# Performance work log

Measured on AMD Instinct MI355X. Metric: run time of the kernel, lower is better.

The kernel has to match this reference:

```python
import math
import jax, jax.numpy as jnp
from jax import lax
import numpy as np

D_MODEL = 2048
BATCH = 4
SEQ = 2048
DEPTH = 4
DEC_BATCH = 2
DEC_SEQ = 16384

GRID_W = 64
NA_HEADS = 16
NA_HEAD_DIM = 64
NA_WIDTH = NA_HEADS * NA_HEAD_DIM
NA_KH_MAX = 8
NA_KW = 16
LRU_WIDTH = 512
LRU_BLOCKS = 8
LRU_BLOCK_DIM = LRU_WIDTH // LRU_BLOCKS
LRU_CONV = 4
LRU_C = 8.0
S5_WIDTH = 512
S5_GROUP = 16
S5_GROUPS = S5_WIDTH // S5_GROUP
S5_STATE = 64
MIX_WIDTH = NA_WIDTH + LRU_WIDTH + S5_WIDTH
IN_WIDTH = 3 * NA_WIDTH + 2 * LRU_WIDTH + S5_WIDTH
D_FF = 4 * D_MODEL
EPS = 1e-6


def _rmsnorm(x, g):
    xf = x.astype(jnp.float32)
    y = xf * lax.rsqrt(jnp.mean(xf * xf, axis=-1, keepdims=True) + EPS)
    return (y * g.astype(jnp.float32)).astype(x.dtype)


def _neighbourhood_attention(q, k, v, rpb):
    b, t, _ = q.shape
    rows = t // GRID_W
    kh = min(NA_KH_MAX, rows)
    shp = (b, rows, GRID_W, NA_HEADS, NA_HEAD_DIM)
    q = q.reshape(shp) * (NA_HEAD_DIM ** -0.5)
    k = k.reshape(shp)
    v = v.reshape(shp)
    cols = np.arange(GRID_W)
    col_start = np.clip(cols - NA_KW // 2, 0, GRID_W - NA_KW)
    col_idx = col_start[:, None] + np.arange(NA_KW)[None, :]
    dc_idx = col_idx - cols[:, None] + (NA_KW - 1)
    bias_cols = rpb[:, :, dc_idx]

    def row_block(r):
        rs = jnp.clip(r - kh // 2, 0, rows - kh)
        k_rows = lax.dynamic_slice_in_dim(k, rs, kh, axis=1)
        v_rows = lax.dynamic_slice_in_dim(v, rs, kh, axis=1)
        k_win = k_rows[:, :, col_idx]
        v_win = v_rows[:, :, col_idx]
        q_r = lax.dynamic_index_in_dim(q, r, axis=1, keepdims=False)
        s = jnp.einsum('bwhd,bawkhd->bwhak', q_r, k_win).astype(jnp.float32)
        dr = rs + jnp.arange(kh) - r + (NA_KH_MAX - 1)
        bias = jnp.take(bias_cols, dr, axis=1)
        s = s + jnp.transpose(bias, (2, 0, 1, 3)).astype(jnp.float32)[None]
        p = jax.nn.softmax(s.reshape(b, GRID_W, NA_HEADS, kh * NA_KW), axis=-1)
        p = p.reshape(b, GRID_W, NA_HEADS, kh, NA_KW).astype(v.dtype)
        return jnp.einsum('bwhak,bawkhd->bwhd', p, v_win)

    out = lax.map(row_block, jnp.arange(rows))
    return jnp.transpose(out, (1, 0, 2, 3, 4)).reshape(b, t, NA_WIDTH)


def _linear_scan(a, u, reverse):
    def combine(e1, e2):
        a1, b1 = e1
        a2, b2 = e2
        return a1 * a2, a2 * b1 + b2
    return lax.associative_scan(combine, (a, u), reverse=reverse, axis=1)[1]


def _rglru_direction(xc, w_a, b_a, w_x, b_x, lam, reverse):
    bsz, t, _ = xc.shape
    xb = xc.reshape(bsz, t, LRU_BLOCKS, LRU_BLOCK_DIM)
    r = jax.nn.sigmoid(jnp.einsum('btnj,njk->btnk', xb, w_a).reshape(bsz, t, LRU_WIDTH) + b_a)
    i = jax.nn.sigmoid(jnp.einsum('btnj,njk->btnk', xb, w_x).reshape(bsz, t, LRU_WIDTH) + b_x)
    log_a = LRU_C * r.astype(jnp.float32) * jax.nn.log_sigmoid(lam.astype(jnp.float32))
    a = jnp.exp(log_a)
    mult = jnp.sqrt(-jnp.expm1(2.0 * log_a))
    u = mult * (i * xc).astype(jnp.float32)
    return _linear_scan(a, u, reverse)


def _rglru_branch(xr, gate, conv_w, conv_b, w_a, b_a, w_x, b_x, lam):
    t = xr.shape[1]
    left = LRU_CONV // 2
    xp = jnp.pad(xr, ((0, 0), (left, LRU_CONV - 1 - left), (0, 0)))
    xc = sum(xp[:, j:j + t] * conv_w[j] for j in range(LRU_CONV)) + conv_b
    h = (_rglru_direction(xc, w_a[0], b_a[0], w_x[0], b_x[0], lam[0], False)
         + _rglru_direction(xc, w_a[1], b_a[1], w_x[1], b_x[1], lam[1], True))
    return h.astype(xr.dtype) * jax.nn.gelu(gate)


def _s5_direction(u, a_re, a_im, log_dt, b_re, b_im, c_re, c_im, reverse):
    f32 = jnp.float32
    a_re = a_re.astype(f32)
    a_im = a_im.astype(f32)
    b_re = b_re.astype(f32)
    b_im = b_im.astype(f32)
    dt = jnp.exp(log_dt.astype(f32))[:, None]
    mag = jnp.exp(a_re * dt)
    lb_re = mag * jnp.cos(a_im * dt)
    lb_im = mag * jnp.sin(a_im * dt)
    den = a_re * a_re + a_im * a_im
    n_re = lb_re - 1.0
    n_im = lb_im
    co_re = (n_re * a_re + n_im * a_im) / den
    co_im = (n_im * a_re - n_re * a_im) / den
    bb_re = co_re[..., None] * b_re - co_im[..., None] * b_im
    bb_im = co_re[..., None] * b_im + co_im[..., None] * b_re
    in_re = jnp.einsum('btgh,gph->btgp', u, bb_re)
    in_im = jnp.einsum('btgh,gph->btgp', u, bb_im)
    ar = jnp.broadcast_to(lb_re, in_re.shape)
    ai = jnp.broadcast_to(lb_im, in_re.shape)

    def combine(e1, e2):
        ar1, ai1, br1, bi1 = e1
        ar2, ai2, br2, bi2 = e2
        return (ar1 * ar2 - ai1 * ai2, ar1 * ai2 + ai1 * ar2,
                ar2 * br1 - ai2 * bi1 + br2, ar2 * bi1 + ai2 * br1 + bi2)

    _, _, s_re, s_im = lax.associative_scan(combine, (ar, ai, in_re, in_im), reverse=reverse, axis=1)
    return (jnp.einsum('btgp,ghp->btgh', s_re, c_re.astype(f32))
            - jnp.einsum('btgp,ghp->btgh', s_im, c_im.astype(f32)))


def _s5_branch(xs, a_re, a_im, log_dt, b_re, b_im, c_re, c_im, d, w_glu, b_glu):
    bsz, t, _ = xs.shape
    xf = xs.astype(jnp.float32)
    u = xf.reshape(bsz, t, S5_GROUPS, S5_GROUP)
    y = (_s5_direction(u, a_re[0], a_im[0], log_dt[0], b_re[0], b_im[0], c_re[0], c_im[0], False)
         + _s5_direction(u, a_re[1], a_im[1], log_dt[1], b_re[1], b_im[1], c_re[1], c_im[1], True))
    y = y.reshape(bsz, t, S5_WIDTH) + d.astype(jnp.float32) * xf
    y = jax.nn.gelu(y).astype(xs.dtype)
    return y * jax.nn.sigmoid(y @ w_glu + b_glu)


def _mixer(h, w_in, na_rpb, lru_conv_w, lru_conv_b, lru_w_a, lru_b_a, lru_w_x, lru_b_x, lru_lambda,
           s5_a_re, s5_a_im, s5_log_dt, s5_b_re, s5_b_im, s5_c_re, s5_c_im, s5_d, s5_w_glu, s5_b_glu,
           g_out, w_out):
    z = h @ w_in
    q, k, v, xr, gate, xs = jnp.split(
        z, [NA_WIDTH, 2 * NA_WIDTH, 3 * NA_WIDTH, 3 * NA_WIDTH + LRU_WIDTH, 3 * NA_WIDTH + 2 * LRU_WIDTH], axis=-1)
    ya = _neighbourhood_attention(q, k, v, na_rpb)
    yb = _rglru_branch(xr, gate, lru_conv_w, lru_conv_b, lru_w_a, lru_b_a, lru_w_x, lru_b_x, lru_lambda)
    yc = _s5_branch(xs, s5_a_re, s5_a_im, s5_log_dt, s5_b_re, s5_b_im, s5_c_re, s5_c_im, s5_d, s5_w_glu, s5_b_glu)
    ga, gb, gc = jnp.split(g_out, [NA_WIDTH, NA_WIDTH + LRU_WIDTH])
    y = jnp.concatenate([_rmsnorm(ya, ga), _rmsnorm(yb, gb), _rmsnorm(yc, gc)], axis=-1)
    return y @ w_out


def _trunk(x, norm_mix_g, w_in, na_rpb, lru_conv_w, lru_conv_b, lru_w_a, lru_b_a, lru_w_x, lru_b_x,
           lru_lambda, s5_a_re, s5_a_im, s5_log_dt, s5_b_re, s5_b_im, s5_c_re, s5_c_im, s5_d, s5_w_glu,
           s5_b_glu, g_out, w_out, norm_mlp_g, w_mlp_up, w_mlp_down, final_g):
    for l in range(DEPTH):
        h = _rmsnorm(x, norm_mix_g[l])
        x = x + _mixer(h, w_in[l], na_rpb[l], lru_conv_w[l], lru_conv_b[l], lru_w_a[l], lru_b_a[l],
                       lru_w_x[l], lru_b_x[l], lru_lambda[l], s5_a_re[l], s5_a_im[l], s5_log_dt[l],
                       s5_b_re[l], s5_b_im[l], s5_c_re[l], s5_c_im[l], s5_d[l], s5_w_glu[l], s5_b_glu[l],
                       g_out[l], w_out[l])
        h = _rmsnorm(x, norm_mlp_g[l])
        x = x + jnp.square(jax.nn.relu(h @ w_mlp_up[l])) @ w_mlp_down[l]
    return _rmsnorm(x, final_g)


def setup_inputs(seed: int = 0) -> dict:
    key = jax.random.key(seed)
    ks = jax.random.split(key, 32)
    f32 = jnp.float32
    L = DEPTH

    def nrm(k, shape, scale):
        return jax.random.normal(k, shape, f32) * scale

    x_prompt = nrm(ks[0], (BATCH, SEQ, D_MODEL), 1.0)
    x_sample = nrm(ks[1], (DEC_BATCH, DEC_SEQ, D_MODEL), 1.0)
    norm_mix_g = 1.0 + nrm(ks[2], (L, D_MODEL), 0.02)
    w_in = nrm(ks[3], (L, D_MODEL, IN_WIDTH), D_MODEL ** -0.5)
    na_rpb = nrm(ks[4], (L, NA_HEADS, 2 * NA_KH_MAX - 1, 2 * NA_KW - 1), 0.1)
    lru_conv_w = nrm(ks[5], (L, LRU_CONV, LRU_WIDTH), LRU_CONV ** -0.5)
    lru_conv_b = nrm(ks[6], (L, LRU_WIDTH), 0.01)
    lru_w_a = nrm(ks[7], (L, 2, LRU_BLOCKS, LRU_BLOCK_DIM, LRU_BLOCK_DIM), LRU_BLOCK_DIM ** -0.5)
    lru_b_a = nrm(ks[8], (L, 2, LRU_WIDTH), 0.01)
    lru_w_x = nrm(ks[9], (L, 2, LRU_BLOCKS, LRU_BLOCK_DIM, LRU_BLOCK_DIM), LRU_BLOCK_DIM ** -0.5)
    lru_b_x = nrm(ks[10], (L, 2, LRU_WIDTH), 0.01)
    a_pow = jax.random.uniform(ks[11], (L, 2, LRU_WIDTH), f32, 0.9, 0.999)
    s_l = a_pow ** (1.0 / LRU_C)
    lru_lambda = jnp.log(s_l) - jnp.log1p(-s_l)
    n_idx = jnp.arange(S5_STATE, dtype=f32)
    s5_a_re = -0.5 + nrm(ks[12], (L, 2, S5_GROUPS, S5_STATE), 0.01)
    s5_a_im = math.pi * n_idx + nrm(ks[13], (L, 2, S5_GROUPS, S5_STATE), 0.01)
    s5_log_dt = jax.random.uniform(ks[14], (L, 2, S5_GROUPS), f32, math.log(1e-3), math.log(1e-1))
    s5_b_re = nrm(ks[15], (L, 2, S5_GROUPS, S5_STATE, S5_GROUP), (2 * S5_GROUP) ** -0.5)
    s5_b_im = nrm(ks[16], (L, 2, S5_GROUPS, S5_STATE, S5_GROUP), (2 * S5_GROUP) ** -0.5)
    s5_c_re = nrm(ks[17], (L, 2, S5_GROUPS, S5_GROUP, S5_STATE), (2 * S5_STATE) ** -0.5)
    s5_c_im = nrm(ks[18], (L, 2, S5_GROUPS, S5_GROUP, S5_STATE), (2 * S5_STATE) ** -0.5)
    s5_d = nrm(ks[19], (L, S5_WIDTH), 1.0)
    s5_w_glu = nrm(ks[20], (L, S5_WIDTH, S5_WIDTH), S5_WIDTH ** -0.5)
    s5_b_glu = nrm(ks[21], (L, S5_WIDTH), 0.01)
    g_out = 1.0 + nrm(ks[22], (L, MIX_WIDTH), 0.02)
    w_out = nrm(ks[23], (L, MIX_WIDTH, D_MODEL), MIX_WIDTH ** -0.5)
    norm_mlp_g = 1.0 + nrm(ks[24], (L, D_MODEL), 0.02)
    w_mlp_up = nrm(ks[25], (L, D_MODEL, D_FF), D_MODEL ** -0.5)
    w_mlp_down = nrm(ks[26], (L, D_FF, D_MODEL), D_FF ** -0.5)
    final_g = 1.0 + nrm(ks[27], (D_MODEL,), 0.02)
    return {'x_prompt': x_prompt, 'x_sample': x_sample, 'norm_mix_g': norm_mix_g, 'w_in': w_in,
            'na_rpb': na_rpb, 'lru_conv_w': lru_conv_w, 'lru_conv_b': lru_conv_b, 'lru_w_a': lru_w_a,
            'lru_b_a': lru_b_a, 'lru_w_x': lru_w_x, 'lru_b_x': lru_b_x, 'lru_lambda': lru_lambda,
            's5_a_re': s5_a_re, 's5_a_im': s5_a_im, 's5_log_dt': s5_log_dt, 's5_b_re': s5_b_re,
            's5_b_im': s5_b_im, 's5_c_re': s5_c_re, 's5_c_im': s5_c_im, 's5_d': s5_d,
            's5_w_glu': s5_w_glu, 's5_b_glu': s5_b_glu, 'g_out': g_out, 'w_out': w_out,
            'norm_mlp_g': norm_mlp_g, 'w_mlp_up': w_mlp_up, 'w_mlp_down': w_mlp_down, 'final_g': final_g}


def reference(x_prompt, x_sample, norm_mix_g, w_in, na_rpb, lru_conv_w, lru_conv_b, lru_w_a, lru_b_a,
              lru_w_x, lru_b_x, lru_lambda, s5_a_re, s5_a_im, s5_log_dt, s5_b_re, s5_b_im, s5_c_re,
              s5_c_im, s5_d, s5_w_glu, s5_b_glu, g_out, w_out, norm_mlp_g, w_mlp_up, w_mlp_down, final_g):
    weights = (norm_mix_g, w_in, na_rpb, lru_conv_w, lru_conv_b, lru_w_a, lru_b_a, lru_w_x, lru_b_x,
               lru_lambda, s5_a_re, s5_a_im, s5_log_dt, s5_b_re, s5_b_im, s5_c_re, s5_c_im, s5_d,
               s5_w_glu, s5_b_glu, g_out, w_out, norm_mlp_g, w_mlp_up, w_mlp_down, final_g)
    y_prompt = _trunk(x_prompt, *weights)
    y_sample = _trunk(x_sample, *weights)
    return (y_prompt, y_sample)
```

## Files before the change

kernel.hip:

```cpp
#include <hip/hip_runtime.h>
#include <cstdio>
#include <cstdint>
namespace pg8 {
#define PG8_LAS __attribute__((address_space(3)))
typedef unsigned short bf16_t;
typedef short bf16x8 __attribute__((ext_vector_type(8)));
typedef float f32x4 __attribute__((ext_vector_type(4)));
typedef unsigned u32x4 __attribute__((ext_vector_type(4)));
constexpr int BM = 256, BK = 64, HALF = 128, HTB = HALF * BK * 2  , STAGE_BYTES = 8 * HTB, NXCD = 8, WGM = 8;

__host__ __device__ __forceinline__ int lds_byte(int r, int c) { const int st = (r >> 4) * 2 + (c >> 5), rr = r & 15, cc = c & 31, ob = rr * 64 + cc * 2; return st * 1024 + (ob ^ (((ob >> 9) & 1) << 5)); }
__host__ __device__ __forceinline__ void stage_rc(int b, int& R, int& C) { const int st = b / 1024, sb = b % 1024, swz = sb ^ (((sb >> 9) & 1) << 5); R = (st >> 1) * 16 + swz / 64; C = (st & 1) * 32 + (swz % 64) / 2; }
__host__ __device__ __forceinline__ int perm32(int rho) { const int n = rho >> 4, i = rho & 15; return 8 * (i >> 2) + 4 * n + (i & 3); }

struct Unit { int pm, pn; };
struct Gemm { const bf16_t* A; const bf16_t* Bt; int M, N, K; };

struct StaticOrder {
    int nM, nN, nwg, G, c;
    __host__ __device__ void init(int M, int N, int G_, int c_) { nM = M / BM; nN = N / BM; nwg = nM * nN; G = G_; c = c_; }
    __host__ __device__ bool next(int i, Unit& u) const {
        const long L = (long)i * G + c; if (L >= nwg) return false;
        int wgid = (int)L; { const int q = nwg / NXCD, r = nwg % NXCD, xcd = wgid % NXCD, off = wgid / NXCD; wgid = (xcd < r ? xcd * (q + 1) : r * (q + 1) + (xcd - r) * q) + off; }
        const int nig = WGM * nN, gid = wgid / nig, fm = gid * WGM, gsz = (nM - fm) < WGM ? (nM - fm) : WGM;
        u.pm = fm + ((wgid % nig) % gsz); u.pn = (wgid % nig) / gsz; return true;
    }
    __device__ __forceinline__ void a_ready(const Unit&) const {}
    __device__ __forceinline__ void done(const Unit&) const {}
};
__device__ __forceinline__ unsigned cvt_pk_bf16(float lo, float hi) { unsigned r; asm volatile("v_cvt_pk_bf16_f32 %0, %1, %2" : "=v"(r) : "v"(lo), "v"(hi)); return r; }
template <int ACT> struct EpiBf16 {
    static constexpr bool PERM = true, AFTER_DRAIN = false, HAS_PRE = true;
    bf16_t* O; int ldc; const unsigned long long* SS; PG8_LAS float* tbl;
    template <class Sched> __device__ __forceinline__ void pre_all(const Sched& S, int tid) const {
        unsigned long long v[12]; Unit u;
#pragma unroll
        for (int i = 0; i < 12; ++i) { v[i] = 0ull; if (S.next(i, u)) v[i] = SS[u.pm * BM + (tid & 255)]; }
#pragma unroll
        for (int i = 0; i < 12; ++i) if (tid < 256 && S.next(i, u)) tbl[i * 256 + tid] = 1.f / sqrtf((float)v[i] * (1.f / 1048576.f / 2048.f) + 1e-6f);
    }
    __device__ __forceinline__ void operator()(const f32x4 (&acc)[2][2][4][2], const Unit& u, int wr, int wc, int fr, int fq, int slot) const {
        const int row0 = u.pm * BM + wr * 64 + fr; const int col0 = u.pn * BM + wc * 64 + 8 * fq;
        const unsigned ta = (unsigned)(size_t)(tbl + slot * 256 + wr * 64 + fr);
        float rs[2][4];
#pragma unroll
        for (int ai = 0; ai < 2; ++ai)
#pragma unroll
            for (int m = 0; m < 4; ++m) asm volatile("ds_read_b32 %0, %1 offset:%2" : "=v"(rs[ai][m]) : "v"(ta), "i"((ai * HALF + m * 16) * 4));
        asm volatile("s_waitcnt lgkmcnt(0)" : "+v"(rs[0][0]), "+v"(rs[0][1]), "+v"(rs[0][2]), "+v"(rs[0][3]), "+v"(rs[1][0]), "+v"(rs[1][1]), "+v"(rs[1][2]), "+v"(rs[1][3]));
#pragma unroll
        for (int ai = 0; ai < 2; ++ai)
#pragma unroll
            for (int m = 0; m < 4; ++m) { bf16_t* rowp = O + (size_t)(row0 + ai * HALF + m * 16) * ldc + col0; const float r = rs[ai][m];
#pragma unroll
                for (int bj = 0; bj < 2; ++bj) { f32x4 v0 = acc[ai][bj][m][0] * r, v1 = acc[ai][bj][m][1] * r;
                    if (ACT == 1) {
#pragma unroll
                        for (int j = 0; j < 4; ++j) { const float a = fmaxf(v0[j], 0.f), b = fmaxf(v1[j], 0.f); v0[j] = a * a; v1[j] = b * b; } }
                    u32x4 w; w.x = cvt_pk_bf16(v0[0], v0[1]); w.y = cvt_pk_bf16(v0[2], v0[3]); w.z = cvt_pk_bf16(v1[0], v1[1]); w.w = cvt_pk_bf16(v1[2], v1[3]);
                    *(u32x4*)(rowp + bj * 32) = w; } }
    }
};
struct EpiResid {
    static constexpr bool PERM = true, AFTER_DRAIN = false, HAS_PRE = false;
    const float* Xin0; const float* Xin1; int split; float* Xout; int ldc; bf16_t* XB; unsigned long long* SS;
    __device__ __forceinline__ void operator()(const f32x4 (&acc)[2][2][4][2], const Unit& u, int wr, int wc, int fr, int fq, int) const {
        const int row0 = u.pm * BM + wr * 64 + fr, col0 = u.pn * BM + wc * 64 + 8 * fq;
        const float* Xin = (u.pm * BM < split) ? Xin0 : Xin1 - (size_t)split * ldc;
#pragma unroll
        for (int am = 0; am < 4; ++am) { const int ai = am >> 1, m0 = (am & 1) * 2;
            f32x4 xf[2][2][2]; u32x4 xr[2][2];
            if (Xin0) {
#pragma unroll
                for (int mm = 0; mm < 2; ++mm) { const size_t ro = (size_t)(row0 + ai * HALF + (m0 + mm) * 16) * ldc + col0;
#pragma unroll
                    for (int bj = 0; bj < 2; ++bj) { xf[mm][bj][0] = *(const f32x4*)(Xin + ro + bj * 32); xf[mm][bj][1] = *(const f32x4*)(Xin + ro + bj * 32 + 4); } }
            } else {
#pragma unroll
                for (int mm = 0; mm < 2; ++mm)
#pragma unroll
                    for (int bj = 0; bj < 2; ++bj) xr[mm][bj] = *(const u32x4*)(XB + (size_t)(row0 + ai * HALF + (m0 + mm) * 16) * ldc + col0 + bj * 32);
            }
            asm volatile("" ::: "memory");
#pragma unroll
            for (int mm = 0; mm < 2; ++mm) { const int m = m0 + mm; const int row = row0 + ai * HALF + m * 16; const size_t ro = (size_t)row * ldc + col0; float ss = 0.f;
#pragma unroll
                for (int bj = 0; bj < 2; ++bj) { f32x4 x0, x1;
                    if (Xin0) { x0 = xf[mm][bj][0]; x1 = xf[mm][bj][1]; }
                    else { const u32x4 w = xr[mm][bj];
                        x0 = (f32x4){__uint_as_float(w.x << 16), __uint_as_float(w.x & 0xffff0000u), __uint_as_float(w.y << 16), __uint_as_float(w.y & 0xffff0000u)};
                        x1 = (f32x4){__uint_as_float(w.z << 16), __uint_as_float(w.z & 0xffff0000u), __uint_as_float(w.w << 16), __uint_as_float(w.w & 0xffff0000u)}; }
                    x0 = x0 + acc[ai][bj][m][0]; x1 = x1 + acc[ai][bj][m][1];
                    if (Xout) { *(f32x4*)(Xout + ro + bj * 32) = x0; *(f32x4*)(Xout + ro + bj * 32 + 4) = x1; }
                    else { u32x4 w; w.x = cvt_pk_bf16(x0[0], x0[1]); w.y = cvt_pk_bf16(x0[2], x0[3]); w.z = cvt_pk_bf16(x1[0], x1[1]); w.w = cvt_pk_bf16(x1[2], x1[3]); *(u32x4*)(XB + ro + bj * 32) = w;
#pragma unroll
                        for (int j = 0; j < 4; ++j) { const float lo = __uint_as_float(w[j] << 16), hi = __uint_as_float(w[j] & 0xffff0000u); ss += lo * lo + hi * hi; } } }
                if (!Xout) { ss += __shfl_xor(ss, 16); ss += __shfl_xor(ss, 32); if (fq == 0) atomicAdd(SS + row, (unsigned long long)(ss * 1048576.f + 0.5f)); } }
            asm volatile("" ::: "memory");
        }
    }
};
struct EpiGlu {
    static constexpr bool PERM = true, AFTER_DRAIN = false, HAS_PRE = false;
    const bf16_t* YG; bf16_t* Y; const float* bias; int ldy; int ycol0;
    __device__ __forceinline__ void operator()(const f32x4 (&acc)[2][2][4][2], const Unit& u, int wr, int wc, int fr, int fq, int) const {
        const int row0 = u.pm * BM + wr * 64 + fr; const int col0 = u.pn * BM + wc * 64 + 8 * fq;
        f32x4 bb[2][2];
#pragma unroll
        for (int bj = 0; bj < 2; ++bj) { bb[bj][0] = *(const f32x4*)(bias + col0 + bj * 32); bb[bj][1] = *(const f32x4*)(bias + col0 + bj * 32 + 4); }
#pragma unroll
        for (int ai = 0; ai < 2; ++ai) {
            u32x4 gl[4][2];
#pragma unroll
            for (int m = 0; m < 4; ++m)
#pragma unroll
                for (int bj = 0; bj < 2; ++bj) gl[m][bj] = *(const u32x4*)(YG + (size_t)(row0 + ai * HALF + m * 16) * 512 + col0 + bj * 32);
            asm volatile("" ::: "memory");
#pragma unroll
            for (int m = 0; m < 4; ++m) { const int row = row0 + ai * HALF + m * 16;
#pragma unroll
                for (int bj = 0; bj < 2; ++bj) { const int col = col0 + bj * 32; const u32x4 g = gl[m][bj];
                    const f32x4 v0 = acc[ai][bj][m][0] + bb[bj][0], v1 = acc[ai][bj][m][1] + bb[bj][1];
                    float o[8];
#pragma unroll
                    for (int j = 0; j < 4; ++j) { const unsigned gw0 = g[j >> 1], gw1 = g[2 + (j >> 1)];
                        const float y0 = __uint_as_float((j & 1) ? (gw0 & 0xffff0000u) : (gw0 << 16)), y1 = __uint_as_float((j & 1) ? (gw1 & 0xffff0000u) : (gw1 << 16));
                        o[j] = y0 * __builtin_amdgcn_rcpf(1.f + __expf(-v0[j])); o[4 + j] = y1 * __builtin_amdgcn_rcpf(1.f + __expf(-v1[j])); }
                    u32x4 w; w.x = cvt_pk_bf16(o[0], o[1]); w.y = cvt_pk_bf16(o[2], o[3]); w.z = cvt_pk_bf16(o[4], o[5]); w.w = cvt_pk_bf16(o[6], o[7]);
                    *(u32x4*)(Y + (size_t)row * ldy + ycol0 + col) = w; } }
            asm volatile("" ::: "memory");
        }
    }
};

template <class Epi, class Sched, bool ALIGN_EPI = false, bool SP2 = false>
__device__ __forceinline__ void gemm_phase(PG8_LAS unsigned char* lds, const Gemm g, const Sched& S, const Epi& E) {
    int tid_ = threadIdx.x; asm volatile("" : "+v"(tid_));
    const int tid = tid_, wid = __builtin_amdgcn_readfirstlane(tid >> 6), lane = tid & 63, wr = wid >> 2, wc = wid & 3, fr = lane & 15, fq = lane >> 4;
    const int K = g.K, nt = K / BK;
    unsigned voffA[2], voffB[2];
#pragma unroll
    for (int i = 0; i < 2; ++i) { int R, C; stage_rc(tid * 16 + i * 8192, R, C); const int Rb = Epi::PERM ? (64 * (R >> 5) + perm32(R & 31)) : R;
        voffA[i] = (unsigned)(R * K + C) * 2u; voffB[i] = (unsigned)(Rb * K + C) * 2u; }
    const size_t kstep = (size_t)(BK * 2);
    const size_t hstep = (size_t)HALF * K * 2;
    const size_t hstepB = Epi::PERM ? (size_t)32 * K * 2 : hstep;
    const size_t tstep = 2 * hstep;
    const unsigned ldsw = (unsigned)wid * 1024u;
    const int aoff = lds_byte(wr * 64 + fr, fq * 8), boff = lds_byte(wc * 32 + fr, fq * 8);
#define PG8_SA(b, h) (((b) * 2 + (h)) * HTB)
#define PG8_SB(b, h) ((4 + (b) * 2 + (h)) * HTB)
#define PG8_STAGE(bufoff, gbase, voff) do { _Pragma("unroll") for (int _i = 0; _i < 2; ++_i) \
        __builtin_amdgcn_global_load_lds((const unsigned*)((const char*)(gbase) + (voff)[_i]), (PG8_LAS unsigned*)(lds + (bufoff) + ldsw + _i * 8192), 16, 0, 0); } while (0)
#define PG8_LDA(dst, b, h) do { _Pragma("unroll") for (int m = 0; m < 4; ++m) _Pragma("unroll") for (int k = 0; k < 2; ++k) dst[m][k] = *(const PG8_LAS bf16x8*)(lds + PG8_SA(b, h) + aoff + m * 2048 + k * 1024); } while (0)
#define PG8_LDB(dst, b, h) do { _Pragma("unroll") for (int n = 0; n < 2; ++n) _Pragma("unroll") for (int k = 0; k < 2; ++k) dst[n][k] = *(const PG8_LAS bf16x8*)(lds + PG8_SB(b, h) + boff + n * 2048 + k * 1024); } while (0)
#define PG8_MMA(ai, bj, At, Bt) do { __builtin_amdgcn_s_setprio(1); _Pragma("unroll") for (int m = 0; m < 4; ++m) _Pragma("unroll") for (int n = 0; n < 2; ++n) _Pragma("unroll") for (int k = 0; k < 2; ++k) \
        acc[ai][bj][m][n] = __builtin_amdgcn_mfma_f32_16x16x32_bf16(Bt[n][k], At[m][k], acc[ai][bj][m][n], 0, 0, 0); __builtin_amdgcn_s_setprio(0); } while (0)
#define PG8_WAIT_V(n) asm volatile("s_waitcnt vmcnt(" #n ")" ::: "memory")
#define PG8_WAIT_L(n) asm volatile("s_waitcnt lgkmcnt(" #n ")" ::: "memory")
#define PG8_BAR __builtin_amdgcn_s_barrier()
#define PG8_SCHED __builtin_amdgcn_sched_barrier(0)
    Unit cur, nxt; int ui = 0;
    if (!S.next(0, cur)) return;
    if constexpr (Epi::HAS_PRE) E.pre_all(S, tid);
    f32x4 acc[2][2][4][2];
#pragma unroll
    for (int a = 0; a < 2; ++a)
#pragma unroll
        for (int b = 0; b < 2; ++b)
#pragma unroll
            for (int m = 0; m < 4; ++m)
#pragma unroll
                for (int n = 0; n < 2; ++n) acc[a][b][m][n] = (f32x4){0.f, 0.f, 0.f, 0.f};
    bf16x8 At[4][2], B0[2][2], B1[2][2];
    const char* cA = (const char*)g.A + (size_t)cur.pm * tstep; const char* cB = (const char*)g.Bt + (size_t)cur.pn * tstep;
    S.a_ready(cur);
    if constexpr (SP2) {
        PG8_STAGE(PG8_SB(0, 0), cB, voffB); PG8_STAGE(PG8_SB(0, 1), cB + hstepB, voffB); PG8_STAGE(PG8_SA(0, 0), cA, voffA); PG8_STAGE(PG8_SA(0, 1), cA + hstep, voffA);
        if (wr == 1) PG8_BAR;
        PG8_WAIT_V(2); PG8_BAR;
        PG8_STAGE(PG8_SB(1, 0), cB + kstep, voffB); PG8_STAGE(PG8_SA(1, 0), cA + kstep, voffA); PG8_STAGE(PG8_SB(1, 1), cB + hstepB + kstep, voffB);
        PG8_WAIT_V(6); PG8_BAR;
    } else {
        PG8_STAGE(PG8_SB(0, 0), cB, voffB); PG8_STAGE(PG8_SA(0, 0), cA, voffA); PG8_STAGE(PG8_SB(0, 1), cB + hstepB, voffB); PG8_STAGE(PG8_SA(0, 1), cA + hstep, voffA);
        if (wr == 1) PG8_BAR;
        PG8_WAIT_V(4); PG8_BAR;
        PG8_STAGE(PG8_SB(1, 0), cB + kstep, voffB); PG8_STAGE(PG8_SA(1, 0), cA + kstep, voffA); PG8_STAGE(PG8_SB(1, 1), cB + hstepB + kstep, voffB);
        PG8_WAIT_V(6); PG8_BAR;
    }
    for (;;) {
        const bool has_next = S.next(ui + 1, nxt);
        const char* nA = has_next ? (const char*)g.A + (size_t)nxt.pm * tstep : cA; const char* nB = has_next ? (const char*)g.Bt + (size_t)nxt.pn * tstep : cB;
        for (int t = 0; t < nt; t += 2) {
            const bool last = (t == nt - 2);
            const char* a1 = cA + (size_t)(t + 1) * kstep;
            const char* a2 = last ? nA : cA + (size_t)(t + 2) * kstep; const char* b2 = last ? nB : cB + (size_t)(t + 2) * kstep;
            const char* a3 = a2 + kstep; const char* b3 = b2 + kstep;
            if (last && has_next) S.a_ready(nxt);
            if constexpr (SP2) {
            PG8_LDB(B0, 0, 0); PG8_LDB(B1, 0, 1); PG8_SCHED; PG8_LDA(At, 0, 0); PG8_STAGE(PG8_SA(1, 1), a1 + hstep, voffA);
            PG8_WAIT_V(8); PG8_WAIT_L(0); PG8_BAR; PG8_MMA(0, 0, At, B0); PG8_MMA(0, 1, At, B1); PG8_BAR; PG8_SCHED;
            PG8_LDA(At, 0, 1); PG8_STAGE(PG8_SB(0, 0), b2, voffB); PG8_STAGE(PG8_SB(0, 1), b2 + hstepB, voffB); PG8_STAGE(PG8_SA(0, 0), a2, voffA);
            PG8_WAIT_V(8); PG8_WAIT_L(0); PG8_BAR; PG8_MMA(1, 0, At, B0); PG8_MMA(1, 1, At, B1); PG8_BAR; PG8_SCHED;
            PG8_LDB(B0, 1, 0); PG8_LDB(B1, 1, 1); PG8_SCHED; PG8_LDA(At, 1, 0); PG8_STAGE(PG8_SA(0, 1), a2 + hstep, voffA);
            PG8_WAIT_V(8); PG8_WAIT_L(0); PG8_BAR; PG8_MMA(0, 0, At, B0); PG8_MMA(0, 1, At, B1); PG8_BAR; PG8_SCHED;
            PG8_LDA(At, 1, 1); PG8_STAGE(PG8_SB(1, 0), b3, voffB); PG8_STAGE(PG8_SB(1, 1), b3 + hstepB, voffB); PG8_STAGE(PG8_SA(1, 0), a3, voffA);
            PG8_WAIT_V(8); PG8_WAIT_L(0); PG8_BAR; PG8_MMA(1, 0, At, B0); PG8_MMA(1, 1, At, B1); PG8_BAR; PG8_SCHED;
            } else {
            PG8_LDB(B0, 0, 0); PG8_SCHED; PG8_LDA(At, 0, 0); PG8_STAGE(PG8_SA(1, 1), a1 + hstep, voffA);
            PG8_WAIT_L(8); PG8_BAR; PG8_WAIT_L(0); PG8_MMA(0, 0, At, B0); PG8_BAR; PG8_SCHED;
            PG8_LDB(B1, 0, 1); PG8_STAGE(PG8_SB(0, 0), b2, voffB);
            PG8_BAR; PG8_WAIT_L(0); PG8_MMA(0, 1, At, B1); PG8_BAR;
            PG8_LDA(At, 0, 1); PG8_STAGE(PG8_SA(0, 0), a2, voffA);
            PG8_BAR; PG8_WAIT_L(0); PG8_MMA(1, 0, At, B0); PG8_BAR; PG8_SCHED;
            PG8_STAGE(PG8_SB(0, 1), b2 + hstepB, voffB);
            PG8_WAIT_V(6); PG8_BAR; PG8_MMA(1, 1, At, B1); PG8_BAR;
            PG8_LDB(B0, 1, 0); PG8_SCHED; PG8_LDA(At, 1, 0); PG8_STAGE(PG8_SA(0, 1), a2 + hstep, voffA);
            PG8_WAIT_L(8); PG8_BAR; PG8_WAIT_L(0); PG8_MMA(0, 0, At, B0); PG8_BAR; PG8_SCHED;
            PG8_LDB(B1, 1, 1); PG8_STAGE(PG8_SB(1, 0), b3, voffB);
            PG8_BAR; PG8_WAIT_L(0); PG8_MMA(0, 1, At, B1); PG8_BAR;
            PG8_LDA(At, 1, 1); PG8_STAGE(PG8_SA(1, 0), a3, voffA);
            PG8_BAR; PG8_WAIT_L(0); PG8_MMA(1, 0, At, B0); PG8_BAR; PG8_SCHED;
            PG8_STAGE(PG8_SB(1, 1), b3 + hstepB, voffB);
            PG8_WAIT_V(6); PG8_BAR; PG8_MMA(1, 1, At, B1); PG8_BAR;
            }
        }
        if constexpr (ALIGN_EPI) { if (wr == 0) PG8_BAR; }
        if constexpr (!Epi::AFTER_DRAIN) { E(acc, cur, wr, wc, fr, fq, ui); S.done(cur); }
        if (!has_next) break;
#pragma unroll
        for (int a = 0; a < 2; ++a)
#pragma unroll
            for (int b = 0; b < 2; ++b)
#pragma unroll
                for (int m = 0; m < 4; ++m)
#pragma unroll
                    for (int n = 0; n < 2; ++n) acc[a][b][m][n] = (f32x4){0.f, 0.f, 0.f, 0.f};
        cur = nxt; cA = nA; cB = nB; ++ui;
        if constexpr (ALIGN_EPI) { if (wr == 1) PG8_BAR; }
    }
    PG8_WAIT_V(0);
    if constexpr (!ALIGN_EPI) { if (wr == 0) PG8_BAR; }
    PG8_BAR;
    if constexpr (Epi::AFTER_DRAIN) { E.fused(acc, cur, wr, wc, fr, fq, lds, wid, lane); S.done(cur); }
#undef PG8_SA
#undef PG8_SB
#undef PG8_STAGE
#undef PG8_LDA
#undef PG8_LDB
#undef PG8_MMA
#undef PG8_WAIT_V
#undef PG8_WAIT_L
#undef PG8_BAR
#undef PG8_SCHED
}
}

#ifndef MK_ONE_LAUNCH
#define MK_ONE_LAUNCH 1
#endif
#ifndef PROBE_GN2
#define PROBE_GN2 0
#endif
#ifndef PROBE_FIN2
#define PROBE_FIN2 0
#endif
#ifndef PROBE_CAR2
#define PROBE_CAR2 0
#endif
#ifndef PROBE_BAR2
#define PROBE_BAR2 0
#endif
#ifndef PROBE_WIN2
#define PROBE_WIN2 0
#endif
#ifndef PROBE_GLU2
#define PROBE_GLU2 0
#endif
#ifndef PROBE_WOUT2
#define PROBE_WOUT2 0
#endif
#ifndef PROBE_DN2
#define PROBE_DN2 0
#endif
#ifndef PROBE_UP2
#define PROBE_UP2 0
#endif
#ifndef PROBE_PRO2
#define PROBE_PRO2 0
#endif
#ifndef PROBE_NA2
#define PROBE_NA2 0
#endif
#ifndef PROBE_SCAN2
#define PROBE_SCAN2 0
#endif
constexpr int NWAVES = 8, NTHR = 512;
constexpr int DM = 2048, NTOK = 40960, ZW = 4608, DFF = 8192, DEPTH = 4;
constexpr int ZK = 1024, ZV = 2048, ZXR = 3072, ZGT = 3584, ZXS = 4096;
constexpr int MLPC = 8192, NMLPC = NTOK / MLPC;
constexpr int LCH = 32, NLCH = NTOK / LCH;
constexpr int SCH = 64, NSCH = NTOK / SCH;
constexpr float EPS = 1e-6f;
constexpr int PH_PER_LAYER = 14, NPHASE = DEPTH * PH_PER_LAYER + 1;

constexpr size_t MiB = 1u << 20;
constexpr size_t WS_CTL = 0, CTL_ZERO_BYTES = 2 * MiB;
constexpr size_t WS_SS = 65536;
constexpr size_t WS_WIN = 2 * MiB, WS_WOUT = 20 * MiB, WS_WUP = 28 * MiB, WS_WDN = 60 * MiB, WS_WGLU = 92 * MiB;
constexpr size_t WS_TLB = 93 * MiB;
constexpr size_t WS_TBB = 93 * MiB + 65536;
constexpr size_t WS_H = 96 * MiB;
constexpr size_t WS_Z = 256 * MiB;
constexpr size_t WS_Y = 616 * MiB;
constexpr size_t WS_YG = 776 * MiB;
constexpr size_t WS_HF = 816 * MiB;
constexpr size_t WS_TBBF = 94 * MiB;
constexpr size_t WS_TCF = 94 * MiB + 524288;
constexpr size_t WS_TWF = 95 * MiB;
constexpr size_t WS_LAGG = 896 * MiB;
constexpr size_t WS_LCIN = 906 * MiB;
constexpr size_t WS_SEND = 912 * MiB;
constexpr size_t WS_SCIN = 932 * MiB;
constexpr size_t WS_SSQ = 952 * MiB, SSQ_BYTES = (size_t)DEPTH * 2 * NTOK * 8;
constexpr size_t WS_END = 956 * MiB;
constexpr int CW_BAR = 4096;

constexpr int RING_OFF = 0, RING_BYTES = 131072;
constexpr int XTRA_OFF = RING_BYTES, XTRA_BYTES = 12288;
constexpr int LDSCTL_OFF = 163840 - 1024, MISC_OFF = LDSCTL_OFF + 320;
constexpr int LDS_BYTES = 163840;
static_assert(MISC_OFF + 128 <= LDS_BYTES, "LDS map");

#define GAS __attribute__((address_space(1)))
#define LAS __attribute__((address_space(3)))
typedef unsigned short bf16;
typedef unsigned v4u __attribute__((ext_vector_type(4)));
typedef unsigned v2u __attribute__((ext_vector_type(2)));
typedef float f32x4 __attribute__((ext_vector_type(4)));
typedef float f32x2 __attribute__((ext_vector_type(2)));
#define LDS_WAIT() asm volatile("s_waitcnt lgkmcnt(0)" ::: "memory")
#define VM_WAIT() asm volatile("s_waitcnt vmcnt(0)" ::: "memory")
__device__ __forceinline__ unsigned f2bf(float f) { unsigned u = __builtin_bit_cast(unsigned, f); return (u + 0x7fffu + ((u >> 16) & 1u)) >> 16; }
typedef __bf16 bf16x2_t __attribute__((ext_vector_type(2)));
__device__ __forceinline__ unsigned pk2(float lo, float hi) { const f32x2 v = {lo, hi}; return __builtin_bit_cast(unsigned, __builtin_convertvector(v, bf16x2_t)); }
__device__ __forceinline__ unsigned pk2s(float lo, float hi) { return f2bf(lo) | (f2bf(hi) << 16); }
__device__ __forceinline__ float frcp(float x) { return __builtin_amdgcn_rcpf(x); }
__device__ __forceinline__ float fsqrt_(float x) { return __builtin_amdgcn_sqrtf(x); }
__device__ __forceinline__ float bf2f(unsigned b) { return __builtin_bit_cast(float, b << 16); }
__device__ __forceinline__ float bflo(unsigned w) { return __builtin_bit_cast(float, w << 16); }
__device__ __forceinline__ float bfhi(unsigned w) { return __builtin_bit_cast(float, w & 0xffff0000u); }
__device__ __forceinline__ float wave_sum(float v) {
#pragma unroll
    for (int o = 1; o < 64; o <<= 1) v += __shfl_xor(v, o);
    return v;
}
__device__ __forceinline__ float wave_max(float v) {
#pragma unroll
    for (int o = 1; o < 64; o <<= 1) v = fmaxf(v, __shfl_xor(v, o));
    return v;
}
__device__ __forceinline__ float sigmoidf_(float x) { return frcp(1.f + __expf(-x)); }
__device__ __forceinline__ float gelu_tanh(float x) { const float y = 0.7978845608028654f * (x + 0.044715f * x * x * x); const float e = __expf(2.f * y); return x - x * frcp(e + 1.f); }
__device__ __forceinline__ void seq_of(int tok, int& s0, int& T) { if (tok < 8192) { s0 = tok & ~2047; T = 2048; } else { s0 = 8192 + ((tok - 8192) & ~16383); T = 16384; } }

#define XB_TMO      128
#define XB_XCNT(j)  (256  + 64 * (j))
#define XB_XSUB(j)  (1280 + 64 * (j))
#define XB_XGEN(j)  (2304 + 64 * (j))
#define XB_TOP      3328
#define XB_TOPGEN   3392
#define XCD_BAR_WORDS 3456
#define XB_SPIN_CAP (1u << 18)

__device__ __forceinline__ unsigned xb_ld(unsigned* p)              { return __hip_atomic_load(p, __ATOMIC_RELAXED, __HIP_MEMORY_SCOPE_AGENT); }
__device__ __forceinline__ unsigned xb_add(unsigned* p, unsigned v) { return __hip_atomic_fetch_add(p, v, __ATOMIC_RELAXED, __HIP_MEMORY_SCOPE_AGENT); }
__device__ __forceinline__ unsigned xb_xcc_id() { return (unsigned)__builtin_amdgcn_s_getreg((3 << 11) | 20) & 0xFu; }
#define XB_SPIN(cond, bar) do { unsigned _sp = 0; while (cond) { __builtin_amdgcn_s_sleep(1); \
    if ((++_sp & 255u) == 0u) { if (xb_ld(&(bar)[XB_TMO])) break; if (_sp > XB_SPIN_CAP) { atomicAdd(&(bar)[XB_TMO], 1u); break; } } } } while (0)

struct XcdBarrier {
    unsigned* bar; unsigned x;
    volatile LAS unsigned* st;
};

__device__ __forceinline__ XcdBarrier xcd_barrier_post(unsigned* bar, volatile LAS unsigned* st) {
    XcdBarrier b; b.bar = bar; b.x = xb_xcc_id(); b.st = st;
    if (threadIdx.x == 0) (void)xb_add(&bar[XB_XCNT(b.x)], 1u);
    return b;
}
__device__ __forceinline__ void xcd_barrier_complete(unsigned* bar, unsigned x, unsigned& nloc, unsigned& nx) {
    const unsigned G = gridDim.x * gridDim.y * gridDim.z;
    unsigned sum, cnt, mine, sp = 0u;
    for (;;) {
        sum = 0u; cnt = 0u; mine = 0u;
#pragma unroll
        for (unsigned j = 0; j < 16; ++j) { const unsigned c = xb_ld(&bar[XB_XCNT(j)]); sum += c; cnt += (c > 0u) ? 1u : 0u; mine = (j == x) ? c : mine; }
        if (sum == G) break;
        __builtin_amdgcn_s_sleep(1);
        if ((++sp & 255u) == 0u) { if (xb_ld(&bar[XB_TMO])) break; if (sp > XB_SPIN_CAP) { atomicAdd(&bar[XB_TMO], 1u); break; } }
    }
    nloc = mine > 0u ? mine : 1u; nx = cnt > 0u ? cnt : 1u;
}

__device__ __forceinline__ void xcd_barrier(const XcdBarrier& b) {
    asm volatile("s_waitcnt vmcnt(0)" ::: "memory");
    __syncthreads();
    if (threadIdx.x == 0) {
        unsigned* bar = b.bar;
        __builtin_amdgcn_s_waitcnt(0);
        unsigned nloc = b.st[0], nx = b.st[1];
        if (nloc == 0u) { xcd_barrier_complete(bar, b.x, nloc, nx); b.st[0] = nloc; b.st[1] = nx; }
        const unsigned old = xb_add(&bar[XB_XSUB(b.x)], 1u);
        const unsigned gen = old / nloc;
        if (old + 1u == (gen + 1u) * nloc) {
            __builtin_amdgcn_fence(__ATOMIC_RELEASE, "agent");
            asm volatile("s_waitcnt vmcnt(0)" ::: "memory");
            const unsigned og = xb_add(&bar[XB_TOP], 1u);
            const unsigned tg = og / nx;
            if (og + 1u == (tg + 1u) * nx) xb_add(&bar[XB_TOPGEN], 1u);
            else XB_SPIN(xb_ld(&bar[XB_TOPGEN]) == tg, bar);
            __builtin_amdgcn_fence(__ATOMIC_ACQUIRE, "agent");
            xb_add(&bar[XB_XGEN(b.x)], 1u);
            asm volatile("s_waitcnt vmcnt(0)" ::: "memory");
        } else {
            XB_SPIN(xb_ld(&bar[XB_XGEN(b.x)]) == gen, bar);
            __builtin_amdgcn_fence(__ATOMIC_ACQUIRE, "agent");
            asm volatile("s_waitcnt vmcnt(0)" ::: "memory");
        }
    }
    __syncthreads();
}


struct Args { const float* in[28]; float* out; unsigned char* ws; int ph_lo, ph_hi; };
struct Frame {
    LAS unsigned char* lds; unsigned char* ldsg;
    int tid, lane, wave, vcu, G;
};
enum { I_XP = 0, I_XS, I_NMG, I_WIN, I_RPB, I_CW, I_CB, I_LWA, I_LBA, I_LWX, I_LBX, I_LAM, I_ARE, I_AIM, I_LDT, I_BRE, I_BIM, I_CRE, I_CIM, I_SD, I_WGLU, I_BGLU, I_GOUT, I_WOUT, I_NLG, I_WUP, I_WDN, I_FING };

__device__ __forceinline__ void transpose_item(const float* W, int K, int N, bf16* WT, LAS float* scr, int item, int lane, const float* gk) {
    const int nblk = N / 32, kb = item / nblk, nb = item % nblk, k0 = 64 * kb, n0 = 32 * nb;
    float wv[32];
#pragma unroll
    for (int i = 0; i < 32; ++i) wv[i] = W[(size_t)(k0 + 2 * i + (lane >> 5)) * N + n0 + (lane & 31)];
    if (gk) {
#pragma unroll
        for (int i = 0; i < 32; ++i) wv[i] *= gk[k0 + 2 * i + (lane >> 5)]; }
#pragma unroll
    for (int i = 0; i < 32; ++i) scr[(2 * i + (lane >> 5)) * 33 + (lane & 31)] = wv[i];
    LDS_WAIT();
    const int c = lane & 7;
#pragma unroll
    for (int j = 0; j < 4; ++j) { const int n = (lane >> 3) + 8 * j; const LAS float* s = scr + (8 * c) * 33 + n;
        v4u o; o.x = pk2(s[0 * 33], s[1 * 33]); o.y = pk2(s[2 * 33], s[3 * 33]); o.z = pk2(s[4 * 33], s[5 * 33]); o.w = pk2(s[6 * 33], s[7 * 33]);
        *(v4u*)(WT + (size_t)(n0 + n) * K + k0 + 8 * c) = o; }
    LDS_WAIT();
}

__device__ __forceinline__ void xb_row(const float* xrow, bf16* orow, unsigned long long* ss, int lane) {
    const f32x4* xr = (const f32x4*)xrow + lane; f32x4 v[8]; float s = 0.f;
#pragma unroll
    for (int j = 0; j < 8; ++j) { v[j] = xr[64 * j]; s += (v[j].x * v[j].x + v[j].y * v[j].y) + (v[j].z * v[j].z + v[j].w * v[j].w); }
    s = wave_sum(s); if (lane == 0) *ss = (unsigned long long)(s * 1048576.f + 0.5f);
    v2u* o8 = (v2u*)orow + lane;
#pragma unroll
    for (int j = 0; j < 8; ++j) { v2u o; o.x = pk2(v[j].x, v[j].y); o.y = pk2(v[j].z, v[j].w); o8[64 * j] = o; }
}

__device__ __forceinline__ void norm_row_bf16(const float* xrow, const float* g, bf16* orow, int lane) {
    const f32x4* xr = (const f32x4*)xrow + lane; const f32x4* gr = (const f32x4*)g + lane;
    f32x4 v[8]; float s = 0.f;
#pragma unroll
    for (int j = 0; j < 8; ++j) { v[j] = xr[64 * j]; s += (v[j].x * v[j].x + v[j].y * v[j].y) + (v[j].z * v[j].z + v[j].w * v[j].w); }
    const float rstd = 1.f / sqrtf(wave_sum(s) * (1.f / DM) + EPS);
    v2u* o8 = (v2u*)orow + lane;
#pragma unroll
    for (int j = 0; j < 8; ++j) { const f32x4 gg = gr[64 * j]; v2u o; o.x = pk2(v[j].x * rstd * gg.x, v[j].y * rstd * gg.y); o.y = pk2(v[j].z * rstd * gg.z, v[j].w * rstd * gg.w); o8[64 * j] = o; }
}
__device__ __forceinline__ const float* x_row(const Args& a, int l, int row) {
    if (l == 0) return row < 8192 ? a.in[I_XP] + (size_t)row * DM : a.in[I_XS] + (size_t)(row - 8192) * DM;
    return a.out + (size_t)row * DM;
}

__device__ __forceinline__ void ph_prologue(const Args& a, const Frame& F, int l) {
    int tid = threadIdx.x; asm volatile("" : "+v"(tid)); int lane = tid & 63; (void)lane;
    LAS float* scr = (LAS float*)(F.lds + RING_OFF + F.wave * 16384);
    const int gw = F.vcu * NWAVES + F.wave, NGW = F.G * NWAVES;
    constexpr int I_IN = (DM / 64) * (ZW / 32), I_OUT = (DM / 64) * (DM / 32), I_UP = (DM / 64) * (DFF / 32), I_DN = (DFF / 64) * (DM / 32), I_GL = (512 / 64) * (512 / 32);
    constexpr int NITEMS = I_IN + I_OUT + I_UP + I_DN + I_GL;
    unsigned char* ws = a.ws;
    for (int it = gw; it < NITEMS; it += NGW) {
        int r = it;
        if (r < I_IN) { transpose_item(a.in[I_WIN] + (size_t)l * DM * ZW, DM, ZW, (bf16*)(ws + WS_WIN), scr, r, lane, a.in[I_NMG] + (size_t)l * DM); continue; } r -= I_IN;
        if (r < I_OUT) { transpose_item(a.in[I_WOUT] + (size_t)l * DM * DM, DM, DM, (bf16*)(ws + WS_WOUT), scr, r, lane, nullptr); continue; } r -= I_OUT;
        if (r < I_UP) { transpose_item(a.in[I_WUP] + (size_t)l * DM * DFF, DM, DFF, (bf16*)(ws + WS_WUP), scr, r, lane, a.in[I_NLG] + (size_t)l * DM); continue; } r -= I_UP;
        if (r < I_DN) { transpose_item(a.in[I_WDN] + (size_t)l * DFF * DM, DFF, DM, (bf16*)(ws + WS_WDN), scr, r, lane, nullptr); continue; } r -= I_DN;
        transpose_item(a.in[I_WGLU] + (size_t)l * 512 * 512, 512, 512, (bf16*)(ws + WS_WGLU), scr, r, lane, nullptr);
    }
    { const int gt = F.vcu * NTHR + tid;
      if (gt < 4096) {
        const int dir = gt >> 11, g = (gt >> 6) & 31, p = gt & 63; const size_t ix = ((size_t)(l * 2 + dir) * 32 + g) * 64 + p;
        const double are = (double)a.in[I_ARE][ix], aim = (double)a.in[I_AIM][ix]; const double ldt = (double)a.in[I_LDT][(l * 2 + dir) * 32 + g];
        double e = 1.0; { const double x8 = ldt * 0.125; for (int n = 20; n >= 1; --n) e = 1.0 + e * x8 / (double)n; e = e * e; e = e * e; e = e * e; }
        const double dt = e;
        double mag = 1.0; { const double x = are * dt; for (int n = 14; n >= 1; --n) mag = 1.0 + mag * x / (double)n; }
        const double th = aim * dt; const double kq = __builtin_rint(th * 0.15915494309189535); const double r = th - kq * 6.283185307179586476925;
        const double r2 = r * r; double c = 1.0, s = 1.0;
        for (int n = 15; n >= 1; --n) { c = 1.0 - c * r2 / (double)((2 * n - 1) * (2 * n)); s = 1.0 - s * r2 / (double)((2 * n) * (2 * n + 1)); }
        s *= r;
        const double lbr = mag * c, lbi = mag * s, den = are * are + aim * aim, nre = lbr - 1.0, nim = lbi;
        const double cor = (nre * are + nim * aim) / den, coi = (nim * are - nre * aim) / den;
        float* tlb = (float*)(ws + WS_TLB) + (size_t)gt * 2; tlb[0] = (float)lbr; tlb[1] = (float)lbi;
        float* tbb = (float*)(ws + WS_TBB) + (size_t)gt * 32; const float* bre = a.in[I_BRE] + ix * 16; const float* bim = a.in[I_BIM] + ix * 16;
        bf16* bbf = (bf16*)(ws + WS_TBBF);
        for (int h = 0; h < 16; ++h) { const double br = (double)bre[h], bi = (double)bim[h]; const float vr = (float)(cor * br - coi * bi), vi = (float)(cor * bi + coi * br); tbb[h] = vr; tbb[16 + h] = vi;
            const int n = p & 15, gk0 = h >> 3, j = h & 7;
            const unsigned hr = f2bf(vr), hi_ = f2bf(vi); const unsigned lr = f2bf(vr - bf2f(hr)), li = f2bf(vi - bf2f(hi_));
            const size_t fr = ((size_t)((dir * 32 + g) * 8 + (p >> 4)) * 64) * 8, fi = ((size_t)((dir * 32 + g) * 8 + 4 + (p >> 4)) * 64) * 8;
            bbf[fr + (size_t)(n + 16 * gk0) * 8 + j] = (bf16)hr; bbf[fr + (size_t)(n + 16 * (gk0 + 2)) * 8 + j] = (bf16)lr;
            bbf[fi + (size_t)(n + 16 * gk0) * 8 + j] = (bf16)hi_; bbf[fi + (size_t)(n + 16 * (gk0 + 2)) * 8 + j] = (bf16)li; }
      } else if (gt < 4096 + 16384) {
        const int e = gt - 4096, lane_ = e & 63, ks = (e >> 6) & 3, g = (e >> 8) & 31, dir = e >> 13; const int h = lane_ & 15, gk = lane_ >> 4;
        const float* cre = a.in[I_CRE] + (((size_t)(l * 2 + dir) * 32 + g) * 16 + h) * 64; const float* cim = a.in[I_CIM] + (((size_t)(l * 2 + dir) * 32 + g) * 16 + h) * 64;
        bf16* cf = (bf16*)(ws + WS_TCF) + (size_t)e * 8;
        for (int j = 0; j < 8; ++j) { const int P = 16 * (j >> 1) + 4 * ks + gk; cf[j] = (bf16)f2bf((j & 1) ? -cim[P] : cre[P]); }
      } else if (gt >= 20480 && gt < 20480 + 16384) {
        const int e = gt - 20480, lane_ = e & 63, ks = (e >> 6) & 1, cb = (e >> 7) & 3, mat = (e >> 9) & 1, nb = (e >> 10) & 7, dir = e >> 13; const int n = lane_ & 15, gk = lane_ >> 4;
        const float* W = a.in[mat ? I_LWX : I_LWA] + ((size_t)(l * 2 + dir) * 8 + nb) * 4096 + (size_t)(32 * ks + 8 * gk) * 64 + 16 * cb + n;
        bf16* wf = (bf16*)(ws + WS_TWF) + (size_t)e * 8;
        for (int j = 0; j < 8; ++j) wf[j] = (bf16)f2bf(W[j * 64]);
      } }
    if (l == 0) { bf16* XB = (bf16*)(ws + WS_H); unsigned long long* SS = (unsigned long long*)(ws + WS_SSQ);
        for (int m = gw; m < NTOK; m += NGW) xb_row(x_row(a, 0, m), XB + (size_t)m * DM, SS + m, lane); }
}

__device__ __forceinline__ void ph_na_simple(const Args& a, const Frame& F, int l) {
    int tid = threadIdx.x; asm volatile("" : "+v"(tid)); int lane = tid & 63; (void)lane;
    const bf16* Z = (const bf16*)(a.ws + WS_Z); bf16* Y = (bf16*)(a.ws + WS_Y);
    const float* rpb = a.in[I_RPB] + (size_t)l * 16 * 15 * 31;
    float* qs = (float*)(F.ldsg + RING_OFF) + F.wave * 64;
    const long U = (long)NTOK * 16; const long u0 = U * F.vcu / F.G, u1 = U * (F.vcu + 1) / F.G;
    for (long u = u0 + F.wave; u < u1; u += NWAVES) {
        const int tok = (int)(u >> 4), h = (int)(u & 15);
        int s0, T; seq_of(tok, s0, T); const int pos = tok - s0, r = pos >> 6, c = pos & 63, R = T >> 6;
        const int rs = min(max(r - 4, 0), R - 8), cs = min(max(c - 8, 0), 48);
        LDS_WAIT();
        qs[lane] = bf2f(Z[(size_t)tok * ZW + h * 64 + lane]);
        LDS_WAIT();
        float sc[2];
#pragma unroll
        for (int i = 0; i < 2; ++i) {
            const int kk = lane + 64 * i, krow = rs + (kk >> 4), kcol = cs + (kk & 15); const int ktok = s0 + krow * 64 + kcol;
            const v4u* kp = (const v4u*)(Z + (size_t)ktok * ZW + ZK + h * 64);
            float d = 0.f;
#pragma unroll
            for (int j = 0; j < 8; ++j) { const v4u w = kp[j]; const f32x4 q0 = *(const f32x4*)(qs + 8 * j), q1 = *(const f32x4*)(qs + 8 * j + 4);
                d += bflo(w.x) * q0.x + bfhi(w.x) * q0.y + bflo(w.y) * q0.z + bfhi(w.y) * q0.w + bflo(w.z) * q1.x + bfhi(w.z) * q1.y + bflo(w.w) * q1.z + bfhi(w.w) * q1.w; }
            sc[i] = d * 0.125f + rpb[(h * 15 + (krow - r + 7)) * 31 + (kcol - c + 15)];
        }
        const float m = wave_max(fmaxf(sc[0], sc[1])); const float p0 = __expf(sc[0] - m), p1 = __expf(sc[1] - m); const float sum = wave_sum(p0 + p1);
        float acc = 0.f;
        for (int kk = 0; kk < 128; ++kk) {
            const float p = __shfl(kk < 64 ? p0 : p1, kk & 63);
            const int krow = rs + (kk >> 4), kcol = cs + (kk & 15); const int vtok = s0 + krow * 64 + kcol;
            acc += p * bf2f(Z[(size_t)vtok * ZW + ZV + h * 64 + lane]);
        }
        Y[(size_t)tok * DM + h * 64 + lane] = (bf16)f2bf(acc / sum);
    }
}

typedef short s16x4_t __attribute__((ext_vector_type(4)));
__device__ __forceinline__ pg8::bf16x8 v_tr_pair(const LAS unsigned char* p) {
    const s16x4_t lo = __builtin_amdgcn_ds_read_tr16_b64_v4i16((LAS s16x4_t*)p), hi = __builtin_amdgcn_ds_read_tr16_b64_v4i16((LAS s16x4_t*)(p + 512));
    return __builtin_shufflevector(lo, hi, 0, 1, 2, 3, 4, 5, 6, 7);
}
__device__ __forceinline__ void glds16_asm(const void* gsrc, unsigned lds_dst) {
    unsigned keep;
    asm volatile("s_mov_b32 %0, m0\n\ts_mov_b32 m0, %2\n\ts_nop 0\n\tglobal_load_lds_dwordx4 %1, off\n\ts_mov_b32 m0, %0" : "=&s"(keep) : "v"(gsrc), "s"(lds_dst) : "memory");
}
__device__ __forceinline__ void ph_na_mfma(const Args& a, const Frame& F, int l) {
    int tid = threadIdx.x; asm volatile("" : "+v"(tid)); int lane = tid & 63; (void)lane;
    const bf16* Z = (const bf16*)(a.ws + WS_Z); bf16* Y = (bf16*)(a.ws + WS_Y);
    constexpr int KR = 0, VR = 73728, BIAS = 147456, MRG = 149504;
    LAS unsigned char* L = F.lds;
    const int w = F.wave, qt = w & 3, half = w >> 2, q = lane & 15, g = lane >> 4;
    const int c0 = 16 * qt, kc0 = (qt == 0) ? 0 : (qt == 1 ? 8 : (qt == 2 ? 24 : 32)), c = c0 + q, cs = min(max(c - 8, 0), 48);
    const int NIT = (NTOK / 64) * 16; const int i0 = (int)((long)NIT * F.vcu / F.G), i1 = (int)((long)NIT * (F.vcu + 1) / F.G);
#define NA_ITEM(it_, s0_, R_, h_, r_) do { if ((it_) < 2048) { const int _col = (it_) >> 5; r_ = (it_) & 31; R_ = 32; s0_ = (_col >> 4) * 2048; h_ = _col & 15; } \
        else { const int _j = (it_) - 2048, _col = _j >> 8; r_ = _j & 255; R_ = 256; s0_ = 8192 + (_col >> 4) * 16384; h_ = _col & 15; } } while (0)
#define NA_SWZ(col_) (((((col_) >> 3) & 3) << 1) | (((col_) >> 1) & 1))
#define NA_ROW_DMA(zoff_, row_, slotbase_) do { \
        _Pragma("unroll") for (int _j = 0; _j < 2; ++_j) { const int _col = c0 + 8 * _j + (lane >> 3); \
            const bf16* _gp = Z + (size_t)(s0 + (row_) * 64 + _col) * ZW + (zoff_) + h * 64 + (((lane & 7) ^ NA_SWZ(_col)) * 8); \
            glds16_asm(_gp, (unsigned)(size_t)(L + (slotbase_) + (c0 + 8 * _j) * 128)); } } while (0)
#define NA_BAR() asm volatile("s_barrier" ::: "memory")
    pg8::bf16x8 qn0, qn1;
    { int s0, R, h, r; NA_ITEM(i0, s0, R, h, r); const bf16* qp = Z + (size_t)(s0 + r * 64 + c) * ZW + h * 64 + 8 * g; qn0 = *(const pg8::bf16x8*)qp; qn1 = *(const pg8::bf16x8*)(qp + 32); }
    v2u st0, st1, st2, st3; bf16* stp = Y;
    st0 = st1 = st2 = st3 = (v2u){0u, 0u};
    int it = i0;
    while (it < i1) {
        int s0, R, h, r0; NA_ITEM(it, s0, R, h, r0);
        const int m = min(R - r0, i1 - it);
        {
            const int rs = min(max(r0 - 4, 0), R - 8);
#pragma unroll
            for (int i = 0; i < 16; ++i) { const int id = w * 16 + i, t = id >> 6, ri = (id >> 3) & 7, j8 = id & 7, row = rs + ri;
                const int colw = 8 * j8 + (lane >> 3);
                const bf16* gp = Z + (size_t)(s0 + row * 64 + colw) * ZW + (t ? ZV : ZK) + h * 64 + (((lane & 7) ^ NA_SWZ(colw)) * 8);
                glds16_asm(gp, (unsigned)(size_t)(L + (t ? VR : KR) + (row % 9) * 8192 + j8 * 1024)); }
            if (tid < 465) ((LAS float*)(L + BIAS))[tid] = a.in[I_RPB][((size_t)l * 16 + h) * 465 + tid];
            VM_WAIT(); LDS_WAIT();
            __syncthreads();
        }
        float ti[4][2][4];
        { const LAS float* bt = (const LAS float*)(L + BIAS);
#pragma unroll
          for (int kk = 0; kk < 4; ++kk)
#pragma unroll
              for (int blk = 0; blk < 2; ++blk)
#pragma unroll
                  for (int rg = 0; rg < 4; ++rg) { const int col = kc0 + 8 * g + 4 * blk + rg; const int dc = min(max(col - c + 15, 0), 30); const bool valid = (unsigned)(col - cs) < 16u;
                      ti[kk][blk][rg] = valid ? 8.f * bt[(kk + 4 * half + 3) * 31 + dc] : -INFINITY; } }
        if (half == 1) NA_BAR();
        for (int j = 0; j < m; ++j) {
            const int r = r0 + j, rs = min(max(r - 4, 0), R - 8);
            pg8::bf16x8 qf0 = qn0, qf1 = qn1;
            asm volatile("" : "+v"(qf0), "+v"(qf1) :: "memory");
            if (half == 1 && j > 0) { *(v2u*)(stp) = st0; *(v2u*)(stp + 16) = st1; *(v2u*)(stp + 32) = st2; *(v2u*)(stp + 48) = st3; }
            if (it + j + 1 < i1) {
                int s0n, Rn, hn, rn; NA_ITEM(it + j + 1, s0n, Rn, hn, rn);
                if (half == 0 && j + 1 < m) { const int rsn = min(max(rn - 4, 0), Rn - 8); if (rsn > rs) { NA_ROW_DMA(ZK, rsn + 7, KR + ((rsn + 7) % 9) * 8192); NA_ROW_DMA(ZV, rsn + 7, VR + ((rsn + 7) % 9) * 8192); } }
                const bf16* qp = Z + (size_t)(s0n + rn * 64 + c) * ZW + hn * 64 + 8 * g; qn0 = *(const pg8::bf16x8*)qp; qn1 = *(const pg8::bf16x8*)(qp + 32);
            }
            const int tokrow0 = s0 + r * 64;
            f32x4 sc[4][2];
            pg8::bf16x8 kf[4][2][2];
#pragma unroll
            for (int kk = 0; kk < 4; ++kk) { const int row = rs + 4 * half + kk; const LAS unsigned char* kb = L + KR + (row % 9) * 8192;
#pragma unroll
                for (int blk = 0; blk < 2; ++blk) { const int col = kc0 + 8 * (q >> 2) + 4 * blk + (q & 3); const int sw = NA_SWZ(col);
                    kf[kk][blk][0] = *(const LAS pg8::bf16x8*)(kb + col * 128 + ((g ^ sw) * 16)); kf[kk][blk][1] = *(const LAS pg8::bf16x8*)(kb + col * 128 + (((4 + g) ^ sw) * 16)); } }
            const bool interior = (rs == r - 4);
            __builtin_amdgcn_sched_barrier(0);
#pragma unroll
            for (int kk = 0; kk < 4; ++kk)
#pragma unroll
                for (int blk = 0; blk < 2; ++blk) { f32x4 ini = (f32x4){0.f, 0.f, 0.f, 0.f};
                    if (interior) ini = (f32x4){ti[kk][blk][0], ti[kk][blk][1], ti[kk][blk][2], ti[kk][blk][3]};
                    sc[kk][blk] = __builtin_amdgcn_mfma_f32_16x16x32_bf16(kf[kk][blk][0], qf0, ini, 0, 0, 0); }
#pragma unroll
            for (int kk = 0; kk < 4; ++kk)
#pragma unroll
                for (int blk = 0; blk < 2; ++blk) sc[kk][blk] = __builtin_amdgcn_mfma_f32_16x16x32_bf16(kf[kk][blk][1], qf1, sc[kk][blk], 0, 0, 0);
            __builtin_amdgcn_sched_barrier(0);
            if (!interior) {
                const LAS float* bh = (const LAS float*)(L + BIAS) + (rs + 4 * half - r + 7) * 31;
#pragma unroll
                for (int blk = 0; blk < 2; ++blk)
#pragma unroll
                    for (int rg = 0; rg < 4; ++rg) { const int col = kc0 + 8 * g + 4 * blk + rg; const int dc = min(max(col - c + 15, 0), 30); const bool valid = (unsigned)(col - cs) < 16u;
#pragma unroll
                        for (int kk = 0; kk < 4; ++kk) sc[kk][blk][rg] = valid ? sc[kk][blk][rg] + 8.f * bh[kk * 31 + dc] : -INFINITY; }
            }
            float mx = -INFINITY;
#pragma unroll
            for (int kk = 0; kk < 4; ++kk)
#pragma unroll
                for (int blk = 0; blk < 2; ++blk)
#pragma unroll
                    for (int rg = 0; rg < 4; ++rg) mx = fmaxf(mx, sc[kk][blk][rg]);
            mx = fmaxf(mx, __shfl_xor(mx, 16)); mx = fmaxf(mx, __shfl_xor(mx, 32));
            LDS_WAIT();
            __syncthreads();
            pg8::bf16x8 vfr[4][4];
#pragma unroll
            for (int kk = 0; kk < 4; ++kk) { const int row = rs + 4 * half + kk;
                const int colv = kc0 + 8 * g + ((lane & 15) >> 2), sw0 = NA_SWZ(colv), sw1 = NA_SWZ(colv + 4), pq = lane & 3;
                const LAS unsigned char* vb0 = L + VR + (row % 9) * 8192 + colv * 128 + (pq & 1) * 8; const LAS unsigned char* vb1 = vb0 + 512;
#pragma unroll
                for (int db = 0; db < 4; ++db) { const int ch = 2 * db + (pq >> 1);
                    const s16x4_t lo = __builtin_amdgcn_ds_read_tr16_b64_v4i16((LAS s16x4_t*)(vb0 + ((ch ^ sw0) * 16))), hi = __builtin_amdgcn_ds_read_tr16_b64_v4i16((LAS s16x4_t*)(vb1 + ((ch ^ sw1) * 16)));
                    vfr[kk][db] = __builtin_shufflevector(lo, hi, 0, 1, 2, 3, 4, 5, 6, 7); } }
            __builtin_amdgcn_sched_barrier(0);
            pg8::bf16x8 pf[4];
            constexpr float CS = 0.125f * 1.4426950408889634f;
            const float nm = -mx * CS;
#pragma unroll
            for (int kk = 0; kk < 4; ++kk) { float p[8];
#pragma unroll
                for (int blk = 0; blk < 2; ++blk)
#pragma unroll
                    for (int rg = 0; rg < 4; ++rg) p[4 * blk + rg] = __builtin_amdgcn_exp2f(__builtin_fmaf(sc[kk][blk][rg], CS, nm));
                v4u wv; wv.x = pk2(p[0], p[1]); wv.y = pk2(p[2], p[3]); wv.z = pk2(p[4], p[5]); wv.w = pk2(p[6], p[7]); pf[kk] = __builtin_bit_cast(pg8::bf16x8, wv); }
            f32x4 osum = (f32x4){0.f, 0.f, 0.f, 0.f};
            { const v4u onesw = (v4u){0x3f803f80u, 0x3f803f80u, 0x3f803f80u, 0x3f803f80u}; const pg8::bf16x8 ones = __builtin_bit_cast(pg8::bf16x8, onesw);
#pragma unroll
              for (int kk = 0; kk < 4; ++kk) osum = __builtin_amdgcn_mfma_f32_16x16x32_bf16(ones, pf[kk], osum, 0, 0, 0); }
            const float sum = osum[0];
            f32x4 o[4];
#pragma unroll
            for (int db = 0; db < 4; ++db) o[db] = (f32x4){0.f, 0.f, 0.f, 0.f};
#pragma unroll
            for (int kk = 0; kk < 4; ++kk)
#pragma unroll
                for (int db = 0; db < 4; ++db) o[db] = __builtin_amdgcn_mfma_f32_16x16x32_bf16(vfr[kk][db], pf[kk], o[db], 0, 0, 0);
            LAS unsigned char* mg = L + MRG + (qt * 64 + lane) * 48;
            if (half == 0) {
                v4u w0, w1; w0.x = pk2(o[0][0], o[0][1]); w0.y = pk2(o[0][2], o[0][3]); w0.z = pk2(o[1][0], o[1][1]); w0.w = pk2(o[1][2], o[1][3]);
                w1.x = pk2(o[2][0], o[2][1]); w1.y = pk2(o[2][2], o[2][3]); w1.z = pk2(o[3][0], o[3][1]); w1.w = pk2(o[3][2], o[3][3]);
                *(LAS v4u*)mg = w0; *(LAS v4u*)(mg + 16) = w1; *(LAS f32x2*)(mg + 32) = (f32x2){mx, sum};
                VM_WAIT();
            } else {
                const v4u w0 = *(const LAS v4u*)mg, w1 = *(const LAS v4u*)(mg + 16); const f32x2 ml = *(const LAS f32x2*)(mg + 32);
                const float mm = fmaxf(mx, ml.x), a0 = __builtin_amdgcn_exp2f((mx - mm) * CS), a1 = __builtin_amdgcn_exp2f((ml.x - mm) * CS); const float inv = frcp(sum * a0 + ml.y * a1);
                const float sa = a0 * inv, sb = a1 * inv;
                stp = Y + (size_t)(tokrow0 + c) * DM + h * 64 + 4 * g;
                st0.x = pk2(o[0][0] * sa + bflo(w0.x) * sb, o[0][1] * sa + bfhi(w0.x) * sb); st0.y = pk2(o[0][2] * sa + bflo(w0.y) * sb, o[0][3] * sa + bfhi(w0.y) * sb);
                st1.x = pk2(o[1][0] * sa + bflo(w0.z) * sb, o[1][1] * sa + bfhi(w0.z) * sb); st1.y = pk2(o[1][2] * sa + bflo(w0.w) * sb, o[1][3] * sa + bfhi(w0.w) * sb);
                st2.x = pk2(o[2][0] * sa + bflo(w1.x) * sb, o[2][1] * sa + bfhi(w1.x) * sb); st2.y = pk2(o[2][2] * sa + bflo(w1.y) * sb, o[2][3] * sa + bfhi(w1.y) * sb);
                st3.x = pk2(o[3][0] * sa + bflo(w1.z) * sb, o[3][1] * sa + bfhi(w1.z) * sb); st3.y = pk2(o[3][2] * sa + bflo(w1.w) * sb, o[3][3] * sa + bfhi(w1.w) * sb);
            }
            LDS_WAIT();
            __syncthreads();
        }
        if (half == 1) { *(v2u*)(stp) = st0; *(v2u*)(stp + 16) = st1; *(v2u*)(stp + 32) = st2; *(v2u*)(stp + 48) = st3; }
        if (half == 0) NA_BAR();
        it += m;
    }
#undef NA_BAR
#undef NA_ROW_DMA
#undef NA_SWZ
#undef NA_ITEM
    VM_WAIT(); LDS_WAIT();
    __syncthreads();
}

template <int MODE> __device__ __forceinline__ void ph_lru_simple(const Args& a, const Frame& F, int l) {
    int tid = threadIdx.x; asm volatile("" : "+v"(tid)); int lane = tid & 63; (void)lane;
    const bf16* Z = (const bf16*)(a.ws + WS_Z); bf16* Y = (bf16*)(a.ws + WS_Y); float* HF = (float*)(a.ws + WS_HF);
    float* agg = (float*)(a.ws + WS_LAGG); const float* cin = (const float*)(a.ws + WS_LCIN);
    float* xc = (float*)(F.ldsg + RING_OFF);
    const int c = tid, n = c >> 6, k = c & 63;
    float cw[4];
#pragma unroll
    for (int j = 0; j < 4; ++j) cw[j] = a.in[I_CW][((size_t)l * 4 + j) * 512 + c];
    const float cb = a.in[I_CB][(size_t)l * 512 + c];
    for (int ch = F.vcu; ch < NLCH; ch += F.G) {
        const int tok0 = ch * LCH; int s0, T; seq_of(tok0, s0, T); const int s1 = s0 + T;
        __syncthreads();
        for (int t = 0; t < LCH; ++t) { const int tok = tok0 + t; float v = cb;
#pragma unroll
            for (int j = 0; j < 4; ++j) { const int tt = tok + j - 2; if (tt >= s0 && tt < s1) v += cw[j] * bf2f(Z[(size_t)tt * ZW + ZXR + c]); }
            xc[t * 512 + c] = v; }
        __syncthreads();
        for (int dir = 0; dir < 2; ++dir) {
            float wa[64], wx[64];
            const float* pwa = a.in[I_LWA] + ((size_t)(l * 2 + dir) * 8 + n) * 4096 + k; const float* pwx = a.in[I_LWX] + ((size_t)(l * 2 + dir) * 8 + n) * 4096 + k;
#pragma unroll
            for (int j = 0; j < 64; ++j) { wa[j] = pwa[j * 64]; wx[j] = pwx[j * 64]; }
            const float ba = a.in[I_LBA][(size_t)(l * 2 + dir) * 512 + c], bx = a.in[I_LBX][(size_t)(l * 2 + dir) * 512 + c];
            const float lam = a.in[I_LAM][(size_t)(l * 2 + dir) * 512 + c]; const float ls8 = -8.f * log1pf(__expf(-lam));
            float h = MODE ? cin[((size_t)ch * 2 + dir) * 512 + c] : 0.f, P = 1.f;
            for (int st = 0; st < LCH; ++st) {
                const int t = dir ? (LCH - 1 - st) : st; const float* xr = xc + t * 512 + n * 64;
                float pa = ba, px = bx;
#pragma unroll
                for (int j = 0; j < 64; j += 4) { const f32x4 x4 = *(const f32x4*)(xr + j);
                    pa += x4.x * wa[j] + x4.y * wa[j + 1] + x4.z * wa[j + 2] + x4.w * wa[j + 3]; px += x4.x * wx[j] + x4.y * wx[j + 1] + x4.z * wx[j + 2] + x4.w * wx[j + 3]; }
                const float rr = sigmoidf_(pa), ii = sigmoidf_(px), loga = ls8 * rr, av = __expf(loga), mult = sqrtf(fmaxf(-expm1f(2.f * loga), 0.f));
                const float uu = mult * ii * xc[t * 512 + c];
                h = av * h + uu; P *= av;
                if (MODE) { const size_t tok = (size_t)(tok0 + t);
                    if (dir == 0) HF[tok * 512 + c] = h;
                    else { const float gt = bf2f(Z[tok * ZW + ZGT + c]); Y[tok * DM + 1024 + c] = (bf16)f2bf((HF[tok * 512 + c] + h) * gelu_tanh(gt)); } }
            }
            if (!MODE) { float* ag = agg + (((size_t)ch * 2 + dir) * 512 + c) * 2; ag[0] = P; ag[1] = h; }
        }
    }
}

template <int MODE> __device__ __forceinline__ void ph_s5_simple(const Args& a, const Frame& F, int l) {
    int tid = threadIdx.x; asm volatile("" : "+v"(tid)); int lane = tid & 63; (void)lane;
    const bf16* Z = (const bf16*)(a.ws + WS_Z); bf16* YG = (bf16*)(a.ws + WS_YG);
    float* E = (float*)(a.ws + WS_SEND); const float* CIN = (const float*)(a.ws + WS_SCIN);
    const float* TLB = (const float*)(a.ws + WS_TLB); const float* TBB = (const float*)(a.ws + WS_TBB);
    float* Sst = (float*)(F.ldsg + RING_OFF + F.wave * 16384);
    float* Yf = Sst + 2048;
    float* Ub = (float*)(F.ldsg + XTRA_OFF + F.wave * 1024);
    const int gw = F.vcu * NWAVES + F.wave, NGW = F.G * NWAVES;
    for (int u = gw; u < NSCH * 32; u += NGW) {
        const int ch = u >> 5, g = u & 31, tok0 = ch * SCH;
        for (int dir = 0; dir < 2; ++dir) {
            const int dg = dir * 32 + g;
            const float lbr = TLB[((size_t)dg * 64 + lane) * 2], lbi = TLB[((size_t)dg * 64 + lane) * 2 + 1];
            float bbr[16], bbi[16];
            { const f32x4* tb = (const f32x4*)(TBB + ((size_t)dg * 64 + lane) * 32);
#pragma unroll
              for (int q = 0; q < 4; ++q) { const f32x4 x = tb[q], y = tb[4 + q]; bbr[4 * q] = x.x; bbr[4 * q + 1] = x.y; bbr[4 * q + 2] = x.z; bbr[4 * q + 3] = x.w; bbi[4 * q] = y.x; bbi[4 * q + 1] = y.y; bbi[4 * q + 2] = y.z; bbi[4 * q + 3] = y.w; } }
            float cr[64], ci[64];
            if (MODE) { const int h = lane & 15; const f32x4* pr = (const f32x4*)(a.in[I_CRE] + (((size_t)(l * 2 + dir) * 32 + g) * 16 + h) * 64); const f32x4* pi = (const f32x4*)(a.in[I_CIM] + (((size_t)(l * 2 + dir) * 32 + g) * 16 + h) * 64);
#pragma unroll
              for (int q = 0; q < 16; ++q) { const f32x4 x = pr[q], y = pi[q]; cr[4 * q] = x.x; cr[4 * q + 1] = x.y; cr[4 * q + 2] = x.z; cr[4 * q + 3] = x.w; ci[4 * q] = y.x; ci[4 * q + 1] = y.y; ci[4 * q + 2] = y.z; ci[4 * q + 3] = y.w; } }
            float sr = 0.f, si = 0.f;
            if (MODE) { const float* cp = CIN + ((((size_t)ch * 2 + dir) * 32 + g) * 64 + lane) * 2; sr = cp[0]; si = cp[1]; }
            for (int b = 0; b < SCH / 16; ++b) {
                { const int tt = lane >> 2, hq = lane & 3; const int tl = dir ? (SCH - 1 - (16 * b + tt)) : (16 * b + tt);
                  const v2u w = *(const v2u*)(Z + (size_t)(tok0 + tl) * ZW + ZXS + g * 16 + hq * 4);
                  LDS_WAIT();
                  *(f32x4*)(Ub + tt * 16 + hq * 4) = (f32x4){bflo(w.x), bfhi(w.x), bflo(w.y), bfhi(w.y)};
                  LDS_WAIT(); }
                for (int tt = 0; tt < 16; ++tt) {
                    const f32x4 u0 = *(const f32x4*)(Ub + tt * 16), u1 = *(const f32x4*)(Ub + tt * 16 + 4), u2 = *(const f32x4*)(Ub + tt * 16 + 8), u3 = *(const f32x4*)(Ub + tt * 16 + 12);
                    float ir = u0.x * bbr[0] + u0.y * bbr[1] + u0.z * bbr[2] + u0.w * bbr[3] + u1.x * bbr[4] + u1.y * bbr[5] + u1.z * bbr[6] + u1.w * bbr[7]
                             + u2.x * bbr[8] + u2.y * bbr[9] + u2.z * bbr[10] + u2.w * bbr[11] + u3.x * bbr[12] + u3.y * bbr[13] + u3.z * bbr[14] + u3.w * bbr[15];
                    float ii = u0.x * bbi[0] + u0.y * bbi[1] + u0.z * bbi[2] + u0.w * bbi[3] + u1.x * bbi[4] + u1.y * bbi[5] + u1.z * bbi[6] + u1.w * bbi[7]
                             + u2.x * bbi[8] + u2.y * bbi[9] + u2.z * bbi[10] + u2.w * bbi[11] + u3.x * bbi[12] + u3.y * bbi[13] + u3.z * bbi[14] + u3.w * bbi[15];
                    const float nr = lbr * sr - lbi * si + ir, ni = lbr * si + lbi * sr + ii; sr = nr; si = ni;
                    if (MODE) { Sst[(tt * 64 + lane) * 2] = sr; Sst[(tt * 64 + lane) * 2 + 1] = si; }
                }
                if (MODE) {
                    LDS_WAIT();
                    const int h = lane & 15, tq = lane >> 4;
#pragma unroll
                    for (int j = 0; j < 4; ++j) { const int slot = tq * 4 + j; const float* sp = Sst + slot * 128; float y = 0.f;
#pragma unroll
                        for (int p = 0; p < 64; p += 2) { const f32x4 s4 = *(const f32x4*)(sp + 2 * p); y += s4.x * cr[p] - s4.y * ci[p] + s4.z * cr[p + 1] - s4.w * ci[p + 1]; }
                        const int tl = dir ? (SCH - 1 - (16 * b + slot)) : (16 * b + slot);
                        if (dir == 0) Yf[tl * 16 + h] = y; else Yf[tl * 16 + h] += y; }
                    LDS_WAIT();
                }
            }
            if (!MODE) { float* ep = E + ((((size_t)ch * 2 + dir) * 32 + g) * 64 + lane) * 2; ep[0] = sr; ep[1] = si; }
        }
        if (MODE) {
            LDS_WAIT();
            for (int i = 0; i < 32; ++i) { const int idx = lane + 64 * i, tl = idx >> 4, h = idx & 15; const size_t tok = (size_t)(tok0 + tl);
                const float xs = bf2f(Z[tok * ZW + ZXS + g * 16 + h]); const float y = Yf[tl * 16 + h] + a.in[I_SD][(size_t)l * 512 + g * 16 + h] * xs;
                YG[tok * 512 + g * 16 + h] = (bf16)f2bf(gelu_tanh(y)); }
            LDS_WAIT();
        }
    }
}

template <int MODE, int DIR> __device__ __forceinline__ void s5_dir(const Args& a, int l, int lane, int tok0, int gr, LAS unsigned char* st, bf16* yf) {
    const bf16* Z = (const bf16*)(a.ws + WS_Z); bf16* YG = (bf16*)(a.ws + WS_YG);
    float* E = (float*)(a.ws + WS_SEND); const float* CIN = (const float*)(a.ws + WS_SCIN); const float* TLB = (const float*)(a.ws + WS_TLB);
    const int n = lane & 15, g = lane >> 4, dg = DIR * 32 + gr, ch = tok0 / SCH + g;
    pg8::bf16x8 bbf[8], cf[4];
    { const pg8::bf16x8* bp = (const pg8::bf16x8*)(a.ws + WS_TBBF) + (size_t)dg * 8 * 64 + lane;
#pragma unroll
      for (int c = 0; c < 8; ++c) bbf[c] = bp[c * 64]; }
    if (MODE) { const pg8::bf16x8* cp = (const pg8::bf16x8*)(a.ws + WS_TCF) + (size_t)dg * 4 * 64 + lane;
#pragma unroll
      for (int c = 0; c < 4; ++c) cf[c] = cp[c * 64]; }
    float lbr[4], lbi[4], sr[4], si[4];
#pragma unroll
    for (int cb = 0; cb < 4; ++cb) { const size_t ix = ((size_t)dg * 64 + 16 * cb + n) * 2; lbr[cb] = TLB[ix]; lbi[cb] = TLB[ix + 1];
        if (MODE) { const size_t cx = ((((size_t)ch * 2 + DIR) * 32 + gr) * 64 + 16 * cb + n) * 2; sr[cb] = CIN[cx]; si[cb] = CIN[cx + 1]; } else { sr[cb] = 0.f; si[cb] = 0.f; } }
    const float dsk = MODE ? a.in[I_SD][(size_t)l * 512 + 16 * gr + n] : 0.f;
    const bf16* ua = Z + (size_t)(tok0 + (n >> 2) * SCH + (n & 3)) * ZW + ZXS + 16 * gr + 8 * (g & 1);
    bf16* yo = YG + (size_t)(tok0 + g * SCH) * 512 + 16 * gr + n;
    const bf16* xo = Z + (size_t)(tok0 + g * SCH) * ZW + ZXS + 16 * gr + n;
    constexpr int NST = SCH / 4, T0 = DIR ? (SCH - 4) : 0, DT = DIR ? -4 : 4;
    pg8::bf16x8 un = *(const pg8::bf16x8*)(ua + (size_t)T0 * ZW);
    unsigned short ygn[4], xsn[4];
    if (MODE && DIR) {
        VM_WAIT();
#pragma unroll
        for (int rg = 0; rg < 4; ++rg) { ygn[rg] = yf[((T0 >> 2) * 4 + rg) * 64 + lane]; xsn[rg] = xo[(size_t)(T0 + rg) * ZW]; } }
#pragma unroll 1
    for (int step = 0; step < NST; ++step) {
        const int t4 = T0 + DT * step;
        const pg8::bf16x8 u8 = un; unsigned short ygc[4], xsc[4];
        if (MODE && DIR) {
#pragma unroll
            for (int rg = 0; rg < 4; ++rg) { ygc[rg] = ygn[rg]; xsc[rg] = xsn[rg]; } }
        if (step + 1 < NST) { un = *(const pg8::bf16x8*)(ua + (size_t)(t4 + DT) * ZW);
            if (MODE && DIR) {
#pragma unroll
                for (int rg = 0; rg < 4; ++rg) { ygn[rg] = yf[(((t4 + DT) >> 2) * 4 + rg) * 64 + lane]; xsn[rg] = xo[(size_t)(t4 + DT + rg) * ZW]; } } }
        f32x4 in[8];
#pragma unroll
        for (int c = 0; c < 8; ++c) in[c] = __builtin_amdgcn_mfma_f32_16x16x32_bf16(u8, bbf[c], (f32x4){0.f, 0.f, 0.f, 0.f}, 0, 0, 0);
        float str[4][4], sti[4][4];
#pragma unroll
        for (int rr = 0; rr < 4; ++rr) { const int rg = DIR ? 3 - rr : rr;
#pragma unroll
            for (int cb = 0; cb < 4; ++cb) { const float nr = lbr[cb] * sr[cb] - lbi[cb] * si[cb] + in[cb][rg], ni = lbr[cb] * si[cb] + lbi[cb] * sr[cb] + in[4 + cb][rg];
                sr[cb] = nr; si[cb] = ni; str[cb][rg] = nr; sti[cb][rg] = ni; } }
        if (MODE) {
#pragma unroll
            for (int rg = 0; rg < 4; ++rg) { v4u w; w.x = pk2s(str[0][rg], sti[0][rg]); w.y = pk2s(str[1][rg], sti[1][rg]); w.z = pk2s(str[2][rg], sti[2][rg]); w.w = pk2s(str[3][rg], sti[3][rg]);
                *(LAS v4u*)(st + (4 * g + rg) * 272 + n * 16) = w; asm volatile("s_nop 1" ::: "memory"); }
            LDS_WAIT();
            f32x4 y = (f32x4){0.f, 0.f, 0.f, 0.f};
#pragma unroll
            for (int ks = 0; ks < 4; ++ks) { const pg8::bf16x8 sf = *(const LAS pg8::bf16x8*)(st + n * 272 + ks * 64 + g * 16); y = __builtin_amdgcn_mfma_f32_16x16x32_bf16(sf, cf[ks], y, 0, 0, 0); }
            LDS_WAIT();
#pragma unroll
            for (int rg = 0; rg < 4; ++rg) {
                if (DIR == 0) yf[((t4 >> 2) * 4 + rg) * 64 + lane] = (bf16)f2bf(y[rg]);
                else { const float v = y[rg] + bf2f(ygc[rg]) + dsk * bf2f(xsc[rg]); yo[(size_t)(t4 + rg) * 512] = (bf16)f2bf(gelu_tanh(v)); } }
        }
    }
    if (!MODE) {
#pragma unroll
        for (int cb = 0; cb < 4; ++cb) { const size_t cx = ((((size_t)ch * 2 + DIR) * 32 + gr) * 64 + 16 * cb + n) * 2; E[cx] = sr[cb]; E[cx + 1] = si[cb]; } }
}

template <int MODE, int DIR> __device__ __forceinline__ void lru_dir(const Args& a, int l, int lane, int tok0, int nb, int half, const LAS unsigned char* xt, bf16* hf) {
    const bf16* Z = (const bf16*)(a.ws + WS_Z); bf16* Y = (bf16*)(a.ws + WS_Y);
    float* agg = (float*)(a.ws + WS_LAGG); const float* cin = (const float*)(a.ws + WS_LCIN);
    const int n = lane & 15, g = lane >> 4, ch = tok0 / LCH + g;
    pg8::bf16x8 wa[2][2], wx[2][2];
    { const pg8::bf16x8* wp = (const pg8::bf16x8*)(a.ws + WS_TWF) + (size_t)((DIR * 8 + nb) * 2) * 4 * 2 * 64 + lane;
#pragma unroll
      for (int c2 = 0; c2 < 2; ++c2)
#pragma unroll
          for (int ks = 0; ks < 2; ++ks) { wa[c2][ks] = wp[((2 * half + c2) * 2 + ks) * 64]; wx[c2][ks] = wp[(8 + (2 * half + c2) * 2 + ks) * 64]; } }
    pg8::bf16x8 idn[2];
#pragma unroll
    for (int hf = 0; hf < 2; ++hf) { v4u w;
#pragma unroll
        for (int jj = 0; jj < 4; ++jj) { const int k0 = 8 * g + 2 * jj; w[jj] = ((k0 == 16 * hf + n) ? 0x3f80u : 0u) | ((k0 + 1 == 16 * hf + n) ? 0x3f800000u : 0u); }
        idn[hf] = __builtin_bit_cast(pg8::bf16x8, w); }
    float ba[2], bx[2], ls8[2], h[2], P[2];
    const int cch = 64 * nb + 32 * half + n;
#pragma unroll
    for (int c2 = 0; c2 < 2; ++c2) { const int c = cch + 16 * c2; const size_t ix = (size_t)(l * 2 + DIR) * 512 + c;
        ba[c2] = a.in[I_LBA][ix]; bx[c2] = a.in[I_LBX][ix]; ls8[c2] = -8.f * log1pf(__expf(-a.in[I_LAM][ix]));
        h[c2] = MODE ? cin[((size_t)ch * 2 + DIR) * 512 + c] : 0.f; P[c2] = 1.f; }
    const LAS unsigned char* xa = xt + ((n >> 2) * LCH + (n & 3)) * 128 + g * 16;
    bf16* yo = Y + (size_t)(tok0 + g * LCH) * DM + 1024 + cch;
    const bf16* go = Z + (size_t)(tok0 + g * LCH) * ZW + ZGT + cch;
    constexpr int NST = LCH / 4, T0 = DIR ? (LCH - 4) : 0, DT = DIR ? -4 : 4;
    unsigned short yn[2][4], gn[2][4];
    if (MODE && DIR) {
        VM_WAIT();
#pragma unroll
        for (int rg = 0; rg < 4; ++rg)
#pragma unroll
            for (int c2 = 0; c2 < 2; ++c2) { yn[c2][rg] = hf[(((T0 >> 2) * 4 + rg) * 2 + c2) * 64 + lane]; gn[c2][rg] = go[(size_t)(T0 + rg) * ZW + 16 * c2]; } }
#pragma unroll 1
    for (int step = 0; step < NST; ++step) {
        const int t4 = T0 + DT * step;
        unsigned short yc[2][4], gc[2][4];
        if (MODE && DIR) {
#pragma unroll
            for (int rg = 0; rg < 4; ++rg)
#pragma unroll
                for (int c2 = 0; c2 < 2; ++c2) { yc[c2][rg] = yn[c2][rg]; gc[c2][rg] = gn[c2][rg]; }
            if (step + 1 < NST) {
#pragma unroll
                for (int rg = 0; rg < 4; ++rg)
#pragma unroll
                    for (int c2 = 0; c2 < 2; ++c2) { yn[c2][rg] = hf[((((t4 + DT) >> 2) * 4 + rg) * 2 + c2) * 64 + lane]; gn[c2][rg] = go[(size_t)(t4 + DT + rg) * ZW + 16 * c2]; } } }
        const pg8::bf16x8 a0 = *(const LAS pg8::bf16x8*)(xa + t4 * 128), a1 = *(const LAS pg8::bf16x8*)(xa + t4 * 128 + 64);
        const pg8::bf16x8 ah = half ? a1 : a0;
        f32x4 pa[2], px[2], xd[2];
#pragma unroll
        for (int c2 = 0; c2 < 2; ++c2) { const f32x4 z4 = (f32x4){0.f, 0.f, 0.f, 0.f};
            pa[c2] = __builtin_amdgcn_mfma_f32_16x16x32_bf16(a0, wa[c2][0], z4, 0, 0, 0); pa[c2] = __builtin_amdgcn_mfma_f32_16x16x32_bf16(a1, wa[c2][1], pa[c2], 0, 0, 0);
            px[c2] = __builtin_amdgcn_mfma_f32_16x16x32_bf16(a0, wx[c2][0], z4, 0, 0, 0); px[c2] = __builtin_amdgcn_mfma_f32_16x16x32_bf16(a1, wx[c2][1], px[c2], 0, 0, 0);
            xd[c2] = __builtin_amdgcn_mfma_f32_16x16x32_bf16(ah, idn[c2], z4, 0, 0, 0); }
#pragma unroll
        for (int rr = 0; rr < 4; ++rr) { const int rg = DIR ? 3 - rr : rr;
#pragma unroll
            for (int c2 = 0; c2 < 2; ++c2) {
                const float r_ = sigmoidf_(pa[c2][rg] + ba[c2]), i_ = sigmoidf_(px[c2][rg] + bx[c2]); const float loga = ls8[c2] * r_, av = __expf(loga), mult = fsqrt_(fmaxf(1.f - av * av, 0.f));
                h[c2] = av * h[c2] + mult * i_ * xd[c2][rg]; P[c2] *= av;
                if (MODE) {
                    if (DIR == 0) hf[(((t4 >> 2) * 4 + rg) * 2 + c2) * 64 + lane] = (bf16)f2bf(h[c2]);
                    else yo[(size_t)(t4 + rg) * DM + 16 * c2] = (bf16)f2bf((bf2f(yc[c2][rg]) + h[c2]) * gelu_tanh(bf2f(gc[c2][rg]))); } }
        }
    }
    if (!MODE) {
#pragma unroll
        for (int c2 = 0; c2 < 2; ++c2) { float* ag = agg + (((size_t)ch * 2 + DIR) * 512 + cch + 16 * c2) * 2; ag[0] = P[c2]; ag[1] = h[c2]; } }
}
__device__ __forceinline__ void lru_prepass(const Args& a, int l, int lane, int tok0, int nb, LAS unsigned char* xt) {
    const bf16* Z = (const bf16*)(a.ws + WS_Z);
    int s0, T; seq_of(tok0, s0, T); const int s1 = s0 + T;
    const int oc = lane & 7, tg = lane >> 3, cbase = 64 * nb + 8 * oc; float cw[4][8], cbv[8];
    v4u x[19];
    const int tb = tok0 + 16 * tg - 2;
#pragma unroll
    for (int i = 0; i < 19; ++i) { const int tt = tb + i; x[i] = (v4u){0u, 0u, 0u, 0u}; if (tt >= s0 && tt < s1) x[i] = *(const v4u*)(Z + (size_t)tt * ZW + ZXR + cbase); }
#pragma unroll
    for (int tp = 0; tp < 4; ++tp) { const f32x4* wp = (const f32x4*)(a.in[I_CW] + ((size_t)l * 4 + tp) * 512 + cbase); const f32x4 w0 = wp[0], w1 = wp[1];
        cw[tp][0] = w0.x; cw[tp][1] = w0.y; cw[tp][2] = w0.z; cw[tp][3] = w0.w; cw[tp][4] = w1.x; cw[tp][5] = w1.y; cw[tp][6] = w1.z; cw[tp][7] = w1.w; }
    { const f32x4* bp = (const f32x4*)(a.in[I_CB] + (size_t)l * 512 + cbase); const f32x4 b0 = bp[0], b1 = bp[1]; cbv[0] = b0.x; cbv[1] = b0.y; cbv[2] = b0.z; cbv[3] = b0.w; cbv[4] = b1.x; cbv[5] = b1.y; cbv[6] = b1.z; cbv[7] = b1.w; }
    LDS_WAIT();
#pragma unroll
    for (int i = 0; i < 16; ++i) { float acc[8];
#pragma unroll
        for (int e = 0; e < 8; ++e) acc[e] = cbv[e];
#pragma unroll
        for (int tp = 0; tp < 4; ++tp) { const v4u xx = x[i + tp];
            acc[0] += cw[tp][0] * bflo(xx.x); acc[1] += cw[tp][1] * bfhi(xx.x); acc[2] += cw[tp][2] * bflo(xx.y); acc[3] += cw[tp][3] * bfhi(xx.y);
            acc[4] += cw[tp][4] * bflo(xx.z); acc[5] += cw[tp][5] * bfhi(xx.z); acc[6] += cw[tp][6] * bflo(xx.w); acc[7] += cw[tp][7] * bfhi(xx.w); }
        v4u o; o.x = pk2(acc[0], acc[1]); o.y = pk2(acc[2], acc[3]); o.z = pk2(acc[4], acc[5]); o.w = pk2(acc[6], acc[7]);
        *(LAS v4u*)(xt + (16 * tg + i) * 128 + oc * 16) = o; asm volatile("s_nop 1" ::: "memory"); }
    LDS_WAIT();
}
template <int MODE> __device__ __forceinline__ void ph_scan(const Args& a, const Frame& F, int l) {
    int tid = threadIdx.x; asm volatile("" : "+v"(tid)); int lane = tid & 63; (void)lane;
    LAS unsigned char* slab = F.lds + RING_OFF + F.wave * 16384;
    LAS int* ctr = (LAS int*)(F.lds + MISC_OFF + 64);
    __syncthreads(); if (tid == 0) *ctr = 0; __syncthreads();
    constexpr int NLU = (NLCH / 4) * 16, NSU = (NSCH / 4) * 32;
    const int l0 = (int)((long)NLU * F.vcu / F.G), l1 = (int)((long)NLU * (F.vcu + 1) / F.G), s0u = (int)((long)NSU * F.vcu / F.G), s1u = (int)((long)NSU * (F.vcu + 1) / F.G);
    const int nl = l1 - l0, ntot = nl + (s1u - s0u);
    for (;;) {
        int it = 0; if (lane == 0) it = __hip_atomic_fetch_add(ctr, 1, __ATOMIC_RELAXED, __HIP_MEMORY_SCOPE_WORKGROUP);
        it = __builtin_amdgcn_readfirstlane(it);
        if (it >= ntot) break;
        if (it < nl) { const int u = l0 + it, half = u & 1, nb = (u >> 1) & 7, cq = u >> 4, tok0 = cq * 4 * LCH;
            bf16* hf = (bf16*)(a.ws + WS_HF) + (size_t)u * 4096;
            lru_prepass(a, l, lane, tok0, nb, slab);
            lru_dir<MODE, 0>(a, l, lane, tok0, nb, half, slab, hf); lru_dir<MODE, 1>(a, l, lane, tok0, nb, half, slab, hf);
        } else { const int u = s0u + it - nl, gr = u & 31, cq = u >> 5, tok0 = cq * 4 * SCH;
            bf16* yf = (bf16*)(a.ws + WS_HF + 40 * MiB) + (size_t)u * 4096;
            s5_dir<MODE, 0>(a, l, lane, tok0, gr, slab, yf); s5_dir<MODE, 1>(a, l, lane, tok0, gr, slab, yf); }
    }
    LDS_WAIT();
}

__device__ __forceinline__ void ph_carries(const Args& a, const Frame& F, int l) {
    int tid = threadIdx.x; asm volatile("" : "+v"(tid)); int lane = tid & 63; (void)lane;
    constexpr int NL_LONG = 2 * 2 * 512 * (16384 / LCH / 16), NL_SHORT = 4 * 2 * 512 * (2048 / LCH / 16);
    constexpr int NS_LONG = 2 * 2 * 2048 * (16384 / SCH / 16), NS_SHORT = 4 * 2 * 2048 * (2048 / SCH / 16);
    constexpr int NITEM = NL_LONG + NL_SHORT + NS_LONG + NS_SHORT;
    static_assert(NL_LONG % 512 == 0 && NL_SHORT % 512 == 0 && NS_LONG % 512 == 0 && NS_SHORT % 512 == 0, "item classes are whole workgroups");
    for (int base = F.vcu * NTHR; base < NITEM; base += F.G * NTHR) {
        int it = base + tid;
        if (it < NL_LONG + NL_SHORT) {
            const bool lg = it < NL_LONG; if (!lg) it -= NL_LONG;
            const int W = lg ? (16384 / LCH / 16) : (2048 / LCH / 16); const int seg = it & (W - 1), chain = it / W;
            const int c = chain & 511, dir = (chain >> 9) & 1, sq = chain >> 10; const int s0 = lg ? 8192 + sq * 16384 : sq * 2048, T = lg ? 16384 : 2048; const int c0 = s0 / LCH, nc = T / LCH;
            const f32x2* agg = (const f32x2*)(a.ws + WS_LAGG); float* cin = (float*)(a.ws + WS_LCIN);
            f32x2 v[16]; float A = 1.f, B = 0.f;
#pragma unroll
            for (int j = 0; j < 16; ++j) { const int pos = seg * 16 + j, ch = c0 + (dir ? nc - 1 - pos : pos); v[j] = agg[((size_t)ch * 2 + dir) * 512 + c]; }
#pragma unroll
            for (int j = 0; j < 16; ++j) { B = v[j].x * B + v[j].y; A *= v[j].x; }
            for (int off = 1; off < W; off <<= 1) { const float Ap = __shfl_up(A, off, 64), Bp = __shfl_up(B, off, 64); if (seg >= off) { B = A * Bp + B; A = A * Ap; } }
            float carry = __shfl_up(B, 1, 64); if (seg == 0) carry = 0.f;
#pragma unroll
            for (int j = 0; j < 16; ++j) { const int pos = seg * 16 + j, ch = c0 + (dir ? nc - 1 - pos : pos); cin[((size_t)ch * 2 + dir) * 512 + c] = carry; carry = v[j].x * carry + v[j].y; }
        } else {
            it -= NL_LONG + NL_SHORT;
            const bool lg = it < NS_LONG; if (!lg) it -= NS_LONG;
            const int W = lg ? (16384 / SCH / 16) : (2048 / SCH / 16); const int seg = it & (W - 1), chain = it / W;
            const int p = chain & 63, g = (chain >> 6) & 31, dir = (chain >> 11) & 1, sq = chain >> 12; const int s0 = lg ? 8192 + sq * 16384 : sq * 2048, T = lg ? 16384 : 2048; const int c0 = s0 / SCH, nc = T / SCH;
            const float* TLB = (const float*)(a.ws + WS_TLB); const f32x2* E = (const f32x2*)(a.ws + WS_SEND); f32x2* CIN = (f32x2*)(a.ws + WS_SCIN);
            float pr = TLB[((size_t)(dir * 32 + g) * 64 + p) * 2], pi = TLB[((size_t)(dir * 32 + g) * 64 + p) * 2 + 1];
            static_assert(SCH == 64, "lb^SCH by 6 squarings");
#pragma unroll
            for (int i = 0; i < 6; ++i) { const float nr = pr * pr - pi * pi, ni = 2.f * pr * pi; pr = nr; pi = ni; }
            f32x2 v[16]; float Br = 0.f, Bi = 0.f;
#pragma unroll
            for (int j = 0; j < 16; ++j) { const int pos = seg * 16 + j, ch = c0 + (dir ? nc - 1 - pos : pos); v[j] = E[(((size_t)ch * 2 + dir) * 32 + g) * 64 + p]; }
#pragma unroll
            for (int j = 0; j < 16; ++j) { const float nr = pr * Br - pi * Bi + v[j].x, ni = pr * Bi + pi * Br + v[j].y; Br = nr; Bi = ni; }
            float Ar = pr, Ai = pi;
#pragma unroll
            for (int i = 0; i < 4; ++i) { const float nr = Ar * Ar - Ai * Ai, ni = 2.f * Ar * Ai; Ar = nr; Ai = ni; }
            for (int off = 1; off < W; off <<= 1) { const float Apr = __shfl_up(Ar, off, 64), Api = __shfl_up(Ai, off, 64), Bpr = __shfl_up(Br, off, 64), Bpi = __shfl_up(Bi, off, 64);
                if (seg >= off) { const float nbr = Ar * Bpr - Ai * Bpi + Br, nbi = Ar * Bpi + Ai * Bpr + Bi, nar = Ar * Apr - Ai * Api, nai = Ar * Api + Ai * Apr; Br = nbr; Bi = nbi; Ar = nar; Ai = nai; } }
            float cr = __shfl_up(Br, 1, 64), ci = __shfl_up(Bi, 1, 64); if (seg == 0) { cr = 0.f; ci = 0.f; }
#pragma unroll
            for (int j = 0; j < 16; ++j) { const int pos = seg * 16 + j, ch = c0 + (dir ? nc - 1 - pos : pos); CIN[(((size_t)ch * 2 + dir) * 32 + g) * 64 + p] = (f32x2){cr, ci};
                const float nr = pr * cr - pi * ci + v[j].x, ni = pr * ci + pi * cr + v[j].y; cr = nr; ci = ni; }
        }
    }
}

__device__ __forceinline__ void ph_groupnorm(const Args& a, const Frame& F, int l, bf16* dst = nullptr) {
    int tid = threadIdx.x; asm volatile("" : "+v"(tid)); int lane = tid & 63; (void)lane;
    bf16* Y = (bf16*)(a.ws + WS_Y); const float* g = a.in[I_GOUT] + (size_t)l * DM;
    const int gw = F.vcu * NWAVES + F.wave, NGW = F.G * NWAVES;
    for (int m = gw; m < NTOK; m += NGW) {
        v4u* yr = (v4u*)(Y + (size_t)m * DM) + lane;
        v4u w[4]; float ss[4];
#pragma unroll
        for (int j = 0; j < 4; ++j) { w[j] = yr[64 * j]; float s = 0.f;
#pragma unroll
            for (int q = 0; q < 4; ++q) { const float lo = bflo(w[j][q]), hi = bfhi(w[j][q]); s += lo * lo + hi * hi; }
            ss[j] = s; }
        const float sa = wave_sum(ss[0] + ss[1]), sb = wave_sum(ss[2]), sc = wave_sum(ss[3]);
        const float ra = 1.f / sqrtf(sa * (1.f / 1024.f) + EPS), rb = 1.f / sqrtf(sb * (1.f / 512.f) + EPS), rc = 1.f / sqrtf(sc * (1.f / 512.f) + EPS);
#pragma unroll
        for (int j = 0; j < 4; ++j) { const float r = j < 2 ? ra : (j == 2 ? rb : rc); const f32x4* gp = (const f32x4*)(g + 8 * (lane + 64 * j)); const f32x4 g0 = gp[0], g1 = gp[1];
            v4u o; o.x = pk2(bflo(w[j].x) * r * g0.x, bfhi(w[j].x) * r * g0.y); o.y = pk2(bflo(w[j].y) * r * g0.z, bfhi(w[j].y) * r * g0.w);
            o.z = pk2(bflo(w[j].z) * r * g1.x, bfhi(w[j].z) * r * g1.y); o.w = pk2(bflo(w[j].w) * r * g1.z, bfhi(w[j].w) * r * g1.w);
            if (dst) ((v4u*)(dst + (size_t)m * DM) + lane)[64 * j] = o; else yr[64 * j] = o; }
    }
}

__device__ __forceinline__ void ph_norm2(const Args& a, const Frame& F, int l) {
    int tid = threadIdx.x; asm volatile("" : "+v"(tid)); int lane = tid & 63; (void)lane;
    const int gw = F.vcu * NWAVES + F.wave, NGW = F.G * NWAVES; const float* g = a.in[I_NLG] + (size_t)l * DM; bf16* H = (bf16*)(a.ws + WS_H);
    for (int m = gw; m < NTOK; m += NGW) norm_row_bf16(a.out + (size_t)m * DM, g, H + (size_t)m * DM, lane);
}
__device__ __forceinline__ void ph_final(const Args& a, const Frame& F, float* dst = nullptr) {
    int tid = threadIdx.x; asm volatile("" : "+v"(tid)); int lane = tid & 63; (void)lane;
    const int gw = F.vcu * NWAVES + F.wave, NGW = F.G * NWAVES; const f32x4* gr = (const f32x4*)a.in[I_FING] + lane;
    for (int m = gw; m < NTOK; m += NGW) {
        f32x4* xr = (f32x4*)(a.out + (size_t)m * DM) + lane; f32x4 v[8]; float s = 0.f;
#pragma unroll
        for (int j = 0; j < 8; ++j) { v[j] = xr[64 * j]; s += (v[j].x * v[j].x + v[j].y * v[j].y) + (v[j].z * v[j].z + v[j].w * v[j].w); }
        const float rstd = 1.f / sqrtf(wave_sum(s) * (1.f / DM) + EPS);
#pragma unroll
        for (int j = 0; j < 8; ++j) { if (dst) ((f32x4*)(dst + (size_t)m * DM) + lane)[64 * j] = v[j] * rstd * gr[64 * j]; else xr[64 * j] = v[j] * rstd * gr[64 * j]; }
    }
}

__global__ void __launch_bounds__(NTHR, 2) mk_fwd(Args args) {
    extern __shared__ __attribute__((aligned(16))) unsigned char lds[];
    Frame F; F.lds = (LAS unsigned char*)lds; F.ldsg = lds;
    F.tid = threadIdx.x; F.lane = F.tid & 63; F.wave = __builtin_amdgcn_readfirstlane(F.tid >> 6);
    F.G = gridDim.x; { const int bx = blockIdx.x; F.vcu = (F.G % 8 == 0) ? (bx % 8) * (F.G / 8) + bx / 8 : bx; }
    volatile LAS unsigned* MISC = (volatile LAS unsigned*)(F.lds + MISC_OFF);
    for (int u = F.tid; u < (LDS_BYTES - LDSCTL_OFF) / 4; u += NTHR) ((LAS unsigned*)(F.lds + LDSCTL_OFF))[u] = 0u;
    __syncthreads();
    unsigned char* ws = args.ws;
    XcdBarrier bar; bar.bar = (unsigned*)(ws + WS_CTL) + CW_BAR; bar.x = 0; bar.st = nullptr;
#if MK_ONE_LAUNCH
    bar = xcd_barrier_post((unsigned*)(ws + WS_CTL) + CW_BAR, MISC + 8);
#endif
    const int lo = args.ph_lo, hi = args.ph_hi;
#define IN(k) (lo <= (k) && (k) < hi)
#if MK_ONE_LAUNCH
#if PROBE_BAR2
#define SEAM(k) do { if (IN(k) && IN((k) + 1)) { xcd_barrier(bar); xcd_barrier(bar); } } while (0)
#else
#define SEAM(k) do { if (IN(k) && IN((k) + 1)) xcd_barrier(bar); } while (0)
#endif
#else
#define SEAM(k) do { } while (0)
#endif
    for (int l = 0; l < DEPTH; ++l) {
        const int pb = l * PH_PER_LAYER;
        if (IN(pb + 0)) { ph_prologue(args, F, l);
#if PROBE_PRO2
            __syncthreads(); ph_prologue(args, F, l);
#endif
        } SEAM(pb + 0);
        if (IN(pb + 1)) {
            pg8::Gemm g{(const bf16*)(ws + WS_H), (const bf16*)(ws + WS_WIN), NTOK, ZW, DM}; pg8::StaticOrder S; S.init(NTOK, ZW, F.G, (int)blockIdx.x);
            pg8::EpiBf16<0> E{(bf16*)(ws + WS_Z), ZW, (const unsigned long long*)(ws + WS_SSQ) + (size_t)(l * 2) * NTOK, (LAS float*)(F.lds + XTRA_OFF)};
            pg8::gemm_phase<pg8::EpiBf16<0>, pg8::StaticOrder, true, true>(F.lds + RING_OFF, g, S, E);
#if PROBE_WIN2
            pg8::gemm_phase<pg8::EpiBf16<0>, pg8::StaticOrder, true, true>(F.lds + RING_OFF, g, S, E);
#endif
        } SEAM(pb + 1);
        if (IN(pb + 2)) { ph_na_mfma(args, F, l); ph_scan<0>(args, F, l);
#if PROBE_NA2
            __syncthreads(); ph_na_mfma(args, F, l);
#endif
#if PROBE_SCAN2
            ph_scan<0>(args, F, l);
#endif
        } SEAM(pb + 2);
        if (IN(pb + 3)) { ph_carries(args, F, l);
#if PROBE_SCAN2 || PROBE_CAR2
            ph_carries(args, F, l);
#endif
        } SEAM(pb + 3);
        if (IN(pb + 4)) { ph_scan<1>(args, F, l);
#if PROBE_SCAN2
            ph_scan<1>(args, F, l);
#endif
        } SEAM(pb + 4);
        if (IN(pb + 5)) {
            __syncthreads();
            pg8::Gemm g{(const bf16*)(ws + WS_YG), (const bf16*)(ws + WS_WGLU), NTOK, 512, 512}; pg8::StaticOrder S; S.init(NTOK, 512, F.G, (int)blockIdx.x);
            pg8::EpiGlu E{(const bf16*)(ws + WS_YG), (bf16*)(ws + WS_Y), args.in[I_BGLU] + (size_t)l * 512, DM, 1536};
            pg8::gemm_phase<pg8::EpiGlu, pg8::StaticOrder, true, true>(F.lds + RING_OFF, g, S, E);
#if PROBE_GLU2
            pg8::gemm_phase<pg8::EpiGlu, pg8::StaticOrder, true, true>(F.lds + RING_OFF, g, S, E);
#endif
        } SEAM(pb + 5);
        if (IN(pb + 6)) {
#if PROBE_GN2
            ph_groupnorm(args, F, l, (bf16*)(ws + WS_Z));
#endif
            ph_groupnorm(args, F, l); } SEAM(pb + 6);
        if (IN(pb + 7)) {
            pg8::Gemm g{(const bf16*)(ws + WS_Y), (const bf16*)(ws + WS_WOUT), NTOK, DM, DM}; pg8::StaticOrder S; S.init(NTOK, DM, F.G, (int)blockIdx.x);
#if PROBE_WOUT2
            { pg8::EpiResid E2{l == 0 ? args.in[I_XP] : nullptr, l == 0 ? args.in[I_XS] : nullptr, 8192, (float*)(ws + WS_Z), DM, (bf16*)(ws + WS_H), nullptr};
              pg8::gemm_phase<pg8::EpiResid, pg8::StaticOrder, true, true>(F.lds + RING_OFF, g, S, E2); }
#endif
            pg8::EpiResid E{l == 0 ? args.in[I_XP] : nullptr, l == 0 ? args.in[I_XS] : nullptr, 8192, nullptr, DM, (bf16*)(ws + WS_H), (unsigned long long*)(ws + WS_SSQ) + (size_t)(l * 2 + 1) * NTOK};
            pg8::gemm_phase<pg8::EpiResid, pg8::StaticOrder, true, true>(F.lds + RING_OFF, g, S, E);
        } SEAM(pb + 7);
        for (int s = 0; s <= NMLPC; ++s) {
            if (IN(pb + 8 + s)) {
                if (s > 0) {
                    const int c = s - 1;
                    pg8::Gemm g{(const bf16*)(ws + WS_Z + (size_t)(c & 1) * 128 * MiB), (const bf16*)(ws + WS_WDN), MLPC, DM, DFF}; pg8::StaticOrder S; S.init(MLPC, DM, F.G, (int)blockIdx.x);
                    pg8::EpiResid E{nullptr, nullptr, 1 << 30, l + 1 < DEPTH ? nullptr : args.out + (size_t)c * MLPC * DM, DM,
                                    (bf16*)(ws + WS_H) + (size_t)c * MLPC * DM, (unsigned long long*)(ws + WS_SSQ) + (size_t)((l + 1 < DEPTH ? l + 1 : 0) * 2) * NTOK + (size_t)c * MLPC};
#if PROBE_DN2
                    { pg8::EpiResid E2{nullptr, nullptr, 1 << 30, (float*)(ws + WS_Z + 256 * MiB), DM, (bf16*)(ws + WS_H) + (size_t)c * MLPC * DM, nullptr};
                      pg8::gemm_phase<pg8::EpiResid, pg8::StaticOrder, true, true>(F.lds + RING_OFF, g, S, E2); }
#endif
                    pg8::gemm_phase<pg8::EpiResid, pg8::StaticOrder, true, true>(F.lds + RING_OFF, g, S, E);
                }
                if (s < NMLPC) {
                    const int c = s;
                    pg8::Gemm g{(const bf16*)(ws + WS_H) + (size_t)c * MLPC * DM, (const bf16*)(ws + WS_WUP), MLPC, DFF, DM}; pg8::StaticOrder S; S.init(MLPC, DFF, F.G, (int)blockIdx.x);
                    pg8::EpiBf16<1> E{(bf16*)(ws + WS_Z + (size_t)(c & 1) * 128 * MiB), DFF, (const unsigned long long*)(ws + WS_SSQ) + (size_t)(l * 2 + 1) * NTOK + (size_t)c * MLPC, (LAS float*)(F.lds + XTRA_OFF)};
                    pg8::gemm_phase<pg8::EpiBf16<1>, pg8::StaticOrder, true, true>(F.lds + RING_OFF, g, S, E);
#if PROBE_UP2
                    pg8::gemm_phase<pg8::EpiBf16<1>, pg8::StaticOrder, true, true>(F.lds + RING_OFF, g, S, E);
#endif
                }
            } SEAM(pb + 8 + s);
        }
    }
    if (IN(NPHASE - 1)) {
#if PROBE_FIN2
        ph_final(args, F, (float*)(ws + WS_Z));
#endif
        ph_final(args, F); }
#undef IN
#undef SEAM
}

extern "C" void kernel_launch(void* const* d_in, const int* in_sizes, int n_in, void* d_out, int out_size, void* d_ws, size_t ws_size, hipStream_t stream) {
    static int grid = 0;
    if (grid == 0) {
        if (n_in != 28 || out_size != NTOK * DM || ws_size < WS_END) { fprintf(stderr, "kernel_launch: unexpected shapes (n_in %d out %d ws %zu)\n", n_in, out_size, ws_size); grid = -1; return; }
        int dev = 0, cus = 0, per_cu = 0;
        if (hipGetDevice(&dev) != hipSuccess || hipDeviceGetAttribute(&cus, hipDeviceAttributeMultiprocessorCount, dev) != hipSuccess) { grid = -1; return; }
        if (hipFuncSetAttribute((const void*)mk_fwd, hipFuncAttributeMaxDynamicSharedMemorySize, LDS_BYTES) != hipSuccess) { fprintf(stderr, "kernel_launch: hipFuncSetAttribute failed\n"); grid = -1; return; }
        if (hipOccupancyMaxActiveBlocksPerMultiprocessor(&per_cu, (const void*)mk_fwd, NTHR, LDS_BYTES) != hipSuccess || per_cu < 1) fprintf(stderr, "kernel_launch: occupancy query says %d\n", per_cu);
        (void)hipGetLastError();
        grid = cus;
    }
    if (grid < 0) return;
    if (hipMemsetAsync((char*)d_ws + WS_CTL, 0, CTL_ZERO_BYTES, stream) != hipSuccess) return;
    if (hipMemsetAsync((char*)d_ws + WS_SSQ, 0, SSQ_BYTES, stream) != hipSuccess) return;
    Args a{};
    for (int i = 0; i < 28; ++i) a.in[i] = (const float*)d_in[i];
    a.out = (float*)d_out; a.ws = (unsigned char*)d_ws;
#if MK_ONE_LAUNCH
    a.ph_lo = 0; a.ph_hi = NPHASE;
    hipLaunchKernelGGL(mk_fwd, dim3(grid), dim3(NTHR), LDS_BYTES, stream, a);
#else
    for (int ph = 0; ph < NPHASE; ++ph) { a.ph_lo = ph; a.ph_hi = ph + 1; hipLaunchKernelGGL(mk_fwd, dim3(grid), dim3(NTHR), LDS_BYTES, stream, a); }
#endif
}
```

Before: 15.16 ms.

## Store projection output head-major for attention and compact rows for scans

The input-projection GEMM epilogue gets a new mode that writes Q/K/V as head-major planes (head, token, 64) and the LRU/S5 channels into a separate compact 1536-wide row buffer. The attention loads, LRU prepass/scan and S5 scan are re-addressed to these layouts, so each token's head slice is contiguous rather than strided by the 4608-wide row. The attention bias handling is also simplified: the precomputed interior bias path and the ones-MFMA row sum are replaced by per-row bias loads from LDS, scaling after the MFMA, __expf and shuffle reductions. The softmax change adds VALU work and LDS reads per row in exchange for fewer registers.

New measurement: 15.15 ms. About the same (-0.1%).

```diff
diff --git a/kernel.hip b/kernel.hip
--- a/kernel.hip
+++ b/kernel.hip
@@ -52,6 +52,10 @@
         for (int ai = 0; ai < 2; ++ai)
 #pragma unroll
             for (int m = 0; m < 4; ++m) { bf16_t* rowp = O + (size_t)(row0 + ai * HALF + m * 16) * ldc + col0; const float r = rs[ai][m];
+                if (ACT == 2) {
+                    const size_t row = (size_t)(row0 + ai * HALF + m * 16);
+                    rowp = (u.pn < 12) ? O + ((size_t)((u.pn >> 2) * 16 + (u.pn & 3) * 4 + wc) * ldc + row) * 64 + 8 * fq
+                                       : O + (size_t)48 * ldc * 64 + row * 1536 + (u.pn - 12) * 256 + wc * 64 + 8 * fq; }
 #pragma unroll
                 for (int bj = 0; bj < 2; ++bj) { f32x4 v0 = acc[ai][bj][m][0] * r, v1 = acc[ai][bj][m][1] * r;
                     if (ACT == 1) {
@@ -311,6 +315,8 @@
 constexpr size_t WS_TLB = 93 * MiB;
 constexpr size_t WS_TBB = 93 * MiB + 65536;
 constexpr size_t WS_H = 96 * MiB;
+constexpr size_t WS_ZR = 256 * MiB + (size_t)48 * NTOK * 64 * 2;
+constexpr int ZRW = 1536, RXR = 0, RGT = 512, RXS = 1024;
 constexpr size_t WS_Z = 256 * MiB;
 constexpr size_t WS_Y = 616 * MiB;
 constexpr size_t WS_YG = 776 * MiB;
@@ -593,11 +599,11 @@
 #define NA_SWZ(col_) (((((col_) >> 3) & 3) << 1) | (((col_) >> 1) & 1))
 #define NA_ROW_DMA(zoff_, row_, slotbase_) do { \
         _Pragma("unroll") for (int _j = 0; _j < 2; ++_j) { const int _col = c0 + 8 * _j + (lane >> 3); \
-            const bf16* _gp = Z + (size_t)(s0 + (row_) * 64 + _col) * ZW + (zoff_) + h * 64 + (((lane & 7) ^ NA_SWZ(_col)) * 8); \
+            const bf16* _gp = Z + ((size_t)((zoff_) / 64 + h) * NTOK + (s0 + (row_) * 64 + _col)) * 64 + (((lane & 7) ^ NA_SWZ(_col)) * 8); \
             glds16_asm(_gp, (unsigned)(size_t)(L + (slotbase_) + (c0 + 8 * _j) * 128)); } } while (0)
 #define NA_BAR() asm volatile("s_barrier" ::: "memory")
     pg8::bf16x8 qn0, qn1;
-    { int s0, R, h, r; NA_ITEM(i0, s0, R, h, r); const bf16* qp = Z + (size_t)(s0 + r * 64 + c) * ZW + h * 64 + 8 * g; qn0 = *(const pg8::bf16x8*)qp; qn1 = *(const pg8::bf16x8*)(qp + 32); }
+    { int s0, R, h, r; NA_ITEM(i0, s0, R, h, r); const bf16* qp = Z + ((size_t)h * NTOK + (s0 + r * 64 + c)) * 64 + 8 * g; qn0 = *(const pg8::bf16x8*)qp; qn1 = *(const pg8::bf16x8*)(qp + 32); }
     v2u st0, st1, st2, st3; bf16* stp = Y;
     st0 = st1 = st2 = st3 = (v2u){0u, 0u};
     int it = i0;
@@ -609,21 +615,12 @@
 #pragma unroll
             for (int i = 0; i < 16; ++i) { const int id = w * 16 + i, t = id >> 6, ri = (id >> 3) & 7, j8 = id & 7, row = rs + ri;
                 const int colw = 8 * j8 + (lane >> 3);
-                const bf16* gp = Z + (size_t)(s0 + row * 64 + colw) * ZW + (t ? ZV : ZK) + h * 64 + (((lane & 7) ^ NA_SWZ(colw)) * 8);
+                const bf16* gp = Z + ((size_t)((t ? 32 : 16) + h) * NTOK + (s0 + row * 64 + colw)) * 64 + (((lane & 7) ^ NA_SWZ(colw)) * 8);
                 glds16_asm(gp, (unsigned)(size_t)(L + (t ? VR : KR) + (row % 9) * 8192 + j8 * 1024)); }
             if (tid < 465) ((LAS float*)(L + BIAS))[tid] = a.in[I_RPB][((size_t)l * 16 + h) * 465 + tid];
             VM_WAIT(); LDS_WAIT();
             __syncthreads();
         }
-        float ti[4][2][4];
-        { const LAS float* bt = (const LAS float*)(L + BIAS);
-#pragma unroll
-          for (int kk = 0; kk < 4; ++kk)
-#pragma unroll
-              for (int blk = 0; blk < 2; ++blk)
-#pragma unroll
-                  for (int rg = 0; rg < 4; ++rg) { const int col = kc0 + 8 * g + 4 * blk + rg; const int dc = min(max(col - c + 15, 0), 30); const bool valid = (unsigned)(col - cs) < 16u;
-                      ti[kk][blk][rg] = valid ? 8.f * bt[(kk + 4 * half + 3) * 31 + dc] : -INFINITY; } }
         if (half == 1) NA_BAR();
         for (int j = 0; j < m; ++j) {
             const int r = r0 + j, rs = min(max(r - 4, 0), R - 8);
@@ -633,7 +630,7 @@
             if (it + j + 1 < i1) {
                 int s0n, Rn, hn, rn; NA_ITEM(it + j + 1, s0n, Rn, hn, rn);
                 if (half == 0 && j + 1 < m) { const int rsn = min(max(rn - 4, 0), Rn - 8); if (rsn > rs) { NA_ROW_DMA(ZK, rsn + 7, KR + ((rsn + 7) % 9) * 8192); NA_ROW_DMA(ZV, rsn + 7, VR + ((rsn + 7) % 9) * 8192); } }
-                const bf16* qp = Z + (size_t)(s0n + rn * 64 + c) * ZW + hn * 64 + 8 * g; qn0 = *(const pg8::bf16x8*)qp; qn1 = *(const pg8::bf16x8*)(qp + 32);
+                const bf16* qp = Z + ((size_t)hn * NTOK + (s0n + rn * 64 + c)) * 64 + 8 * g; qn0 = *(const pg8::bf16x8*)qp; qn1 = *(const pg8::bf16x8*)(qp + 32);
             }
             const int tokrow0 = s0 + r * 64;
             f32x4 sc[4][2];
@@ -643,35 +640,32 @@
 #pragma unroll
                 for (int blk = 0; blk < 2; ++blk) { const int col = kc0 + 8 * (q >> 2) + 4 * blk + (q & 3); const int sw = NA_SWZ(col);
                     kf[kk][blk][0] = *(const LAS pg8::bf16x8*)(kb + col * 128 + ((g ^ sw) * 16)); kf[kk][blk][1] = *(const LAS pg8::bf16x8*)(kb + col * 128 + (((4 + g) ^ sw) * 16)); } }
-            const bool interior = (rs == r - 4);
+            const LAS float* bh = (const LAS float*)(L + BIAS) + (rs + 4 * half - r + 7) * 31;
+            float bv[4][2][4];
+#pragma unroll
+            for (int blk = 0; blk < 2; ++blk)
+#pragma unroll
+                for (int rg = 0; rg < 4; ++rg) { const int dc = min(max(kc0 + 8 * g + 4 * blk + rg - c + 15, 0), 30);
+#pragma unroll
+                    for (int kk = 0; kk < 4; ++kk) bv[kk][blk][rg] = bh[kk * 31 + dc]; }
             __builtin_amdgcn_sched_barrier(0);
 #pragma unroll
             for (int kk = 0; kk < 4; ++kk)
 #pragma unroll
-                for (int blk = 0; blk < 2; ++blk) { f32x4 ini = (f32x4){0.f, 0.f, 0.f, 0.f};
-                    if (interior) ini = (f32x4){ti[kk][blk][0], ti[kk][blk][1], ti[kk][blk][2], ti[kk][blk][3]};
-                    sc[kk][blk] = __builtin_amdgcn_mfma_f32_16x16x32_bf16(kf[kk][blk][0], qf0, ini, 0, 0, 0); }
+                for (int blk = 0; blk < 2; ++blk) sc[kk][blk] = __builtin_amdgcn_mfma_f32_16x16x32_bf16(kf[kk][blk][0], qf0, (f32x4){0.f, 0.f, 0.f, 0.f}, 0, 0, 0);
 #pragma unroll
             for (int kk = 0; kk < 4; ++kk)
 #pragma unroll
                 for (int blk = 0; blk < 2; ++blk) sc[kk][blk] = __builtin_amdgcn_mfma_f32_16x16x32_bf16(kf[kk][blk][1], qf1, sc[kk][blk], 0, 0, 0);
             __builtin_amdgcn_sched_barrier(0);
-            if (!interior) {
-                const LAS float* bh = (const LAS float*)(L + BIAS) + (rs + 4 * half - r + 7) * 31;
+            float mx = -INFINITY;
+#pragma unroll
+            for (int kk = 0; kk < 4; ++kk)
 #pragma unroll
                 for (int blk = 0; blk < 2; ++blk)
 #pragma unroll
-                    for (int rg = 0; rg < 4; ++rg) { const int col = kc0 + 8 * g + 4 * blk + rg; const int dc = min(max(col - c + 15, 0), 30); const bool valid = (unsigned)(col - cs) < 16u;
-#pragma unroll
-                        for (int kk = 0; kk < 4; ++kk) sc[kk][blk][rg] = valid ? sc[kk][blk][rg] + 8.f * bh[kk * 31 + dc] : -INFINITY; }
-            }
-            float mx = -INFINITY;
-#pragma unroll
-            for (int kk = 0; kk < 4; ++kk)
-#pragma unroll
-                for (int blk = 0; blk < 2; ++blk)
-#pragma unroll
-                    for (int rg = 0; rg < 4; ++rg) mx = fmaxf(mx, sc[kk][blk][rg]);
+                    for (int rg = 0; rg < 4; ++rg) { const int col = kc0 + 8 * g + 4 * blk + rg; const bool valid = (unsigned)(col - cs) < 16u;
+                        const float s = valid ? sc[kk][blk][rg] * 0.125f + bv[kk][blk][rg] : -INFINITY; sc[kk][blk][rg] = s; mx = fmaxf(mx, s); }
             mx = fmaxf(mx, __shfl_xor(mx, 16)); mx = fmaxf(mx, __shfl_xor(mx, 32));
             LDS_WAIT();
             __syncthreads();
@@ -685,21 +679,15 @@
                     const s16x4_t lo = __builtin_amdgcn_ds_read_tr16_b64_v4i16((LAS s16x4_t*)(vb0 + ((ch ^ sw0) * 16))), hi = __builtin_amdgcn_ds_read_tr16_b64_v4i16((LAS s16x4_t*)(vb1 + ((ch ^ sw1) * 16)));
                     vfr[kk][db] = __builtin_shufflevector(lo, hi, 0, 1, 2, 3, 4, 5, 6, 7); } }
             __builtin_amdgcn_sched_barrier(0);
-            pg8::bf16x8 pf[4];
-            constexpr float CS = 0.125f * 1.4426950408889634f;
-            const float nm = -mx * CS;
+            float sum = 0.f; pg8::bf16x8 pf[4];
 #pragma unroll
             for (int kk = 0; kk < 4; ++kk) { float p[8];
 #pragma unroll
                 for (int blk = 0; blk < 2; ++blk)
 #pragma unroll
-                    for (int rg = 0; rg < 4; ++rg) p[4 * blk + rg] = __builtin_amdgcn_exp2f(__builtin_fmaf(sc[kk][blk][rg], CS, nm));
+                    for (int rg = 0; rg < 4; ++rg) { const float e = __expf(sc[kk][blk][rg] - mx); p[4 * blk + rg] = e; sum += e; }
                 v4u wv; wv.x = pk2(p[0], p[1]); wv.y = pk2(p[2], p[3]); wv.z = pk2(p[4], p[5]); wv.w = pk2(p[6], p[7]); pf[kk] = __builtin_bit_cast(pg8::bf16x8, wv); }
-            f32x4 osum = (f32x4){0.f, 0.f, 0.f, 0.f};
-            { const v4u onesw = (v4u){0x3f803f80u, 0x3f803f80u, 0x3f803f80u, 0x3f803f80u}; const pg8::bf16x8 ones = __builtin_bit_cast(pg8::bf16x8, onesw);
-#pragma unroll
-              for (int kk = 0; kk < 4; ++kk) osum = __builtin_amdgcn_mfma_f32_16x16x32_bf16(ones, pf[kk], osum, 0, 0, 0); }
-            const float sum = osum[0];
+            sum += __shfl_xor(sum, 16); sum += __shfl_xor(sum, 32);
             f32x4 o[4];
 #pragma unroll
             for (int db = 0; db < 4; ++db) o[db] = (f32x4){0.f, 0.f, 0.f, 0.f};
@@ -715,7 +703,7 @@
                 VM_WAIT();
             } else {
                 const v4u w0 = *(const LAS v4u*)mg, w1 = *(const LAS v4u*)(mg + 16); const f32x2 ml = *(const LAS f32x2*)(mg + 32);
-                const float mm = fmaxf(mx, ml.x), a0 = __builtin_amdgcn_exp2f((mx - mm) * CS), a1 = __builtin_amdgcn_exp2f((ml.x - mm) * CS); const float inv = frcp(sum * a0 + ml.y * a1);
+                const float mm = fmaxf(mx, ml.x), a0 = __expf(mx - mm), a1 = __expf(ml.x - mm); const float inv = frcp(sum * a0 + ml.y * a1);
                 const float sa = a0 * inv, sb = a1 * inv;
                 stp = Y + (size_t)(tokrow0 + c) * DM + h * 64 + 4 * g;
                 st0.x = pk2(o[0][0] * sa + bflo(w0.x) * sb, o[0][1] * sa + bfhi(w0.x) * sb); st0.y = pk2(o[0][2] * sa + bflo(w0.y) * sb, o[0][3] * sa + bfhi(w0.y) * sb);
@@ -846,7 +834,7 @@
 }
 
 template <int MODE, int DIR> __device__ __forceinline__ void s5_dir(const Args& a, int l, int lane, int tok0, int gr, LAS unsigned char* st, bf16* yf) {
-    const bf16* Z = (const bf16*)(a.ws + WS_Z); bf16* YG = (bf16*)(a.ws + WS_YG);
+    const bf16* Z = (const bf16*)(a.ws + WS_ZR); bf16* YG = (bf16*)(a.ws + WS_YG);
     float* E = (float*)(a.ws + WS_SEND); const float* CIN = (const float*)(a.ws + WS_SCIN); const float* TLB = (const float*)(a.ws + WS_TLB);
     const int n = lane & 15, g = lane >> 4, dg = DIR * 32 + gr, ch = tok0 / SCH + g;
     pg8::bf16x8 bbf[8], cf[4];
@@ -861,16 +849,16 @@
     for (int cb = 0; cb < 4; ++cb) { const size_t ix = ((size_t)dg * 64 + 16 * cb + n) * 2; lbr[cb] = TLB[ix]; lbi[cb] = TLB[ix + 1];
         if (MODE) { const size_t cx = ((((size_t)ch * 2 + DIR) * 32 + gr) * 64 + 16 * cb + n) * 2; sr[cb] = CIN[cx]; si[cb] = CIN[cx + 1]; } else { sr[cb] = 0.f; si[cb] = 0.f; } }
     const float dsk = MODE ? a.in[I_SD][(size_t)l * 512 + 16 * gr + n] : 0.f;
-    const bf16* ua = Z + (size_t)(tok0 + (n >> 2) * SCH + (n & 3)) * ZW + ZXS + 16 * gr + 8 * (g & 1);
+    const bf16* ua = Z + (size_t)(tok0 + (n >> 2) * SCH + (n & 3)) * ZRW + RXS + 16 * gr + 8 * (g & 1);
     bf16* yo = YG + (size_t)(tok0 + g * SCH) * 512 + 16 * gr + n;
-    const bf16* xo = Z + (size_t)(tok0 + g * SCH) * ZW + ZXS + 16 * gr + n;
+    const bf16* xo = Z + (size_t)(tok0 + g * SCH) * ZRW + RXS + 16 * gr + n;
     constexpr int NST = SCH / 4, T0 = DIR ? (SCH - 4) : 0, DT = DIR ? -4 : 4;
-    pg8::bf16x8 un = *(const pg8::bf16x8*)(ua + (size_t)T0 * ZW);
+    pg8::bf16x8 un = *(const pg8::bf16x8*)(ua + (size_t)T0 * ZRW);
     unsigned short ygn[4], xsn[4];
     if (MODE && DIR) {
         VM_WAIT();
 #pragma unroll
-        for (int rg = 0; rg < 4; ++rg) { ygn[rg] = yf[((T0 >> 2) * 4 + rg) * 64 + lane]; xsn[rg] = xo[(size_t)(T0 + rg) * ZW]; } }
+        for (int rg = 0; rg < 4; ++rg) { ygn[rg] = yf[((T0 >> 2) * 4 + rg) * 64 + lane]; xsn[rg] = xo[(size_t)(T0 + rg) * ZRW]; } }
 #pragma unroll 1
     for (int step = 0; step < NST; ++step) {
         const int t4 = T0 + DT * step;
@@ -878,10 +866,10 @@
         if (MODE && DIR) {
 #pragma unroll
             for (int rg = 0; rg < 4; ++rg) { ygc[rg] = ygn[rg]; xsc[rg] = xsn[rg]; } }
-        if (step + 1 < NST) { un = *(const pg8::bf16x8*)(ua + (size_t)(t4 + DT) * ZW);
+        if (step + 1 < NST) { un = *(const pg8::bf16x8*)(ua + (size_t)(t4 + DT) * ZRW);
             if (MODE && DIR) {
 #pragma unroll
-                for (int rg = 0; rg < 4; ++rg) { ygn[rg] = yf[(((t4 + DT) >> 2) * 4 + rg) * 64 + lane]; xsn[rg] = xo[(size_t)(t4 + DT + rg) * ZW]; } } }
+                for (int rg = 0; rg < 4; ++rg) { ygn[rg] = yf[(((t4 + DT) >> 2) * 4 + rg) * 64 + lane]; xsn[rg] = xo[(size_t)(t4 + DT + rg) * ZRW]; } } }
         f32x4 in[8];
 #pragma unroll
         for (int c = 0; c < 8; ++c) in[c] = __builtin_amdgcn_mfma_f32_16x16x32_bf16(u8, bbf[c], (f32x4){0.f, 0.f, 0.f, 0.f}, 0, 0, 0);
@@ -912,7 +900,7 @@
 }
 
 template <int MODE, int DIR> __device__ __forceinline__ void lru_dir(const Args& a, int l, int lane, int tok0, int nb, int half, const LAS unsigned char* xt, bf16* hf) {
-    const bf16* Z = (const bf16*)(a.ws + WS_Z); bf16* Y = (bf16*)(a.ws + WS_Y);
+    const bf16* Z = (const bf16*)(a.ws + WS_ZR); bf16* Y = (bf16*)(a.ws + WS_Y);
     float* agg = (float*)(a.ws + WS_LAGG); const float* cin = (const float*)(a.ws + WS_LCIN);
     const int n = lane & 15, g = lane >> 4, ch = tok0 / LCH + g;
     pg8::bf16x8 wa[2][2], wx[2][2];
@@ -935,7 +923,7 @@
         h[c2] = MODE ? cin[((size_t)ch * 2 + DIR) * 512 + c] : 0.f; P[c2] = 1.f; }
     const LAS unsigned char* xa = xt + ((n >> 2) * LCH + (n & 3)) * 128 + g * 16;
     bf16* yo = Y + (size_t)(tok0 + g * LCH) * DM + 1024 + cch;
-    const bf16* go = Z + (size_t)(tok0 + g * LCH) * ZW + ZGT + cch;
+    const bf16* go = Z + (size_t)(tok0 + g * LCH) * ZRW + RGT + cch;
     constexpr int NST = LCH / 4, T0 = DIR ? (LCH - 4) : 0, DT = DIR ? -4 : 4;
     unsigned short yn[2][4], gn[2][4];
     if (MODE && DIR) {
@@ -943,7 +931,7 @@
 #pragma unroll
         for (int rg = 0; rg < 4; ++rg)
 #pragma unroll
-            for (int c2 = 0; c2 < 2; ++c2) { yn[c2][rg] = hf[(((T0 >> 2) * 4 + rg) * 2 + c2) * 64 + lane]; gn[c2][rg] = go[(size_t)(T0 + rg) * ZW + 16 * c2]; } }
+            for (int c2 = 0; c2 < 2; ++c2) { yn[c2][rg] = hf[(((T0 >> 2) * 4 + rg) * 2 + c2) * 64 + lane]; gn[c2][rg] = go[(size_t)(T0 + rg) * ZRW + 16 * c2]; } }
 #pragma unroll 1
     for (int step = 0; step < NST; ++step) {
         const int t4 = T0 + DT * step;
@@ -957,7 +945,7 @@
 #pragma unroll
                 for (int rg = 0; rg < 4; ++rg)
 #pragma unroll
-                    for (int c2 = 0; c2 < 2; ++c2) { yn[c2][rg] = hf[((((t4 + DT) >> 2) * 4 + rg) * 2 + c2) * 64 + lane]; gn[c2][rg] = go[(size_t)(t4 + DT + rg) * ZW + 16 * c2]; } } }
+                    for (int c2 = 0; c2 < 2; ++c2) { yn[c2][rg] = hf[((((t4 + DT) >> 2) * 4 + rg) * 2 + c2) * 64 + lane]; gn[c2][rg] = go[(size_t)(t4 + DT + rg) * ZRW + 16 * c2]; } } }
         const pg8::bf16x8 a0 = *(const LAS pg8::bf16x8*)(xa + t4 * 128), a1 = *(const LAS pg8::bf16x8*)(xa + t4 * 128 + 64);
         const pg8::bf16x8 ah = half ? a1 : a0;
         f32x4 pa[2], px[2], xd[2];
@@ -982,13 +970,13 @@
         for (int c2 = 0; c2 < 2; ++c2) { float* ag = agg + (((size_t)ch * 2 + DIR) * 512 + cch + 16 * c2) * 2; ag[0] = P[c2]; ag[1] = h[c2]; } }
 }
 __device__ __forceinline__ void lru_prepass(const Args& a, int l, int lane, int tok0, int nb, LAS unsigned char* xt) {
-    const bf16* Z = (const bf16*)(a.ws + WS_Z);
+    const bf16* Z = (const bf16*)(a.ws + WS_ZR);
     int s0, T; seq_of(tok0, s0, T); const int s1 = s0 + T;
     const int oc = lane & 7, tg = lane >> 3, cbase = 64 * nb + 8 * oc; float cw[4][8], cbv[8];
     v4u x[19];
     const int tb = tok0 + 16 * tg - 2;
 #pragma unroll
-    for (int i = 0; i < 19; ++i) { const int tt = tb + i; x[i] = (v4u){0u, 0u, 0u, 0u}; if (tt >= s0 && tt < s1) x[i] = *(const v4u*)(Z + (size_t)tt * ZW + ZXR + cbase); }
+    for (int i = 0; i < 19; ++i) { const int tt = tb + i; x[i] = (v4u){0u, 0u, 0u, 0u}; if (tt >= s0 && tt < s1) x[i] = *(const v4u*)(Z + (size_t)tt * ZRW + RXR + cbase); }
 #pragma unroll
     for (int tp = 0; tp < 4; ++tp) { const f32x4* wp = (const f32x4*)(a.in[I_CW] + ((size_t)l * 4 + tp) * 512 + cbase); const f32x4 w0 = wp[0], w1 = wp[1];
         cw[tp][0] = w0.x; cw[tp][1] = w0.y; cw[tp][2] = w0.z; cw[tp][3] = w0.w; cw[tp][4] = w1.x; cw[tp][5] = w1.y; cw[tp][6] = w1.z; cw[tp][7] = w1.w; }
@@ -1152,10 +1140,10 @@
         } SEAM(pb + 0);
         if (IN(pb + 1)) {
             pg8::Gemm g{(const bf16*)(ws + WS_H), (const bf16*)(ws + WS_WIN), NTOK, ZW, DM}; pg8::StaticOrder S; S.init(NTOK, ZW, F.G, (int)blockIdx.x);
-            pg8::EpiBf16<0> E{(bf16*)(ws + WS_Z), ZW, (const unsigned long long*)(ws + WS_SSQ) + (size_t)(l * 2) * NTOK, (LAS float*)(F.lds + XTRA_OFF)};
-            pg8::gemm_phase<pg8::EpiBf16<0>, pg8::StaticOrder, true, true>(F.lds + RING_OFF, g, S, E);
+            pg8::EpiBf16<2> E{(bf16*)(ws + WS_Z), NTOK, (const unsigned long long*)(ws + WS_SSQ) + (size_t)(l * 2) * NTOK, (LAS float*)(F.lds + XTRA_OFF)};
+            pg8::gemm_phase<pg8::EpiBf16<2>, pg8::StaticOrder, true, true>(F.lds + RING_OFF, g, S, E);
 #if PROBE_WIN2
-            pg8::gemm_phase<pg8::EpiBf16<0>, pg8::StaticOrder, true, true>(F.lds + RING_OFF, g, S, E);
+            pg8::gemm_phase<pg8::EpiBf16<2>, pg8::StaticOrder, true, true>(F.lds + RING_OFF, g, S, E);
 #endif
         } SEAM(pb + 1);
         if (IN(pb + 2)) { ph_na_mfma(args, F, l); ph_scan<0>(args, F, l);
```
